# Kernel tuning notes

Hardware: AMD Instinct MI355X
Metric: run time of the kernel (lower is better)

## Reference

```python
"""Hybrid decoder block: parallel gated token mixers (short gated convolution + RWKV-7 time mixing)
merged by per-channel sigmoid gates, product-key expert retrieval (PEER) channel mixer,
Gemma-3n-style per-layer input embeddings, pre-RMSNorm, final RMSNorm.

Inputs:  x (BATCH, SEQ, D_MODEL) float32, p (DEPTH, BATCH, SEQ, PLE_DIM) float32, plus
         per-layer parameters stacked along a leading DEPTH axis.
Output:  (BATCH, SEQ, D_MODEL).
All mixing is causal: position t reads positions <= t only.
"""
import jax, jax.numpy as jnp
from jax import lax

D_MODEL = 1024
BATCH = 8
SEQ = 8192
DEPTH = 1

CONV_DIM = 512
CONV_K = 3
RWKV_HEADS = 8
RWKV_HEAD_DIM = 64
RWKV_DIM = RWKV_HEADS * RWKV_HEAD_DIM
DECAY_RANK = 64
ICLR_RANK = 64
GATE_RANK = 128
DECAY_SCALE = 0.6065306597126334
GN_EPS = 64e-5
CONV_PROJ = 3 * CONV_DIM
RWKV_PROJ = 3 * RWKV_DIM + DECAY_RANK + ICLR_RANK + GATE_RANK
GATE_PROJ = 2 * D_MODEL
IN_PROJ = CONV_PROJ + RWKV_PROJ + GATE_PROJ
PEER_HEADS = 8
PEER_NKEYS = 128
PEER_EXPERTS = PEER_NKEYS * PEER_NKEYS
PEER_QDIM = 256
PEER_HALF = PEER_QDIM // 2
PEER_TOPK = 16
PEER_TOKEN_BLOCK = 128
PLE_DIM = 256
NORM_EPS = 1e-6


def rmsnorm(x, g):
    xf = x.astype(jnp.float32)
    y = xf * lax.rsqrt(jnp.mean(xf * xf, axis=-1, keepdims=True) + NORM_EPS)
    return y.astype(x.dtype) * g


def short_conv_mixer(z, conv_w, conv_b):
    gate_b, gate_c, x_in = jnp.split(z, 3, axis=-1)
    u = gate_c * x_in
    y = lax.conv_general_dilated(u, conv_w[:, None, :], window_strides=(1,), padding=[(CONV_K - 1, 0)],
                                 dimension_numbers=('NWC', 'WIO', 'NWC'), feature_group_count=CONV_DIM)
    return gate_b * (y + conv_b)


def rwkv7_scan(r, w, k, v, kk, a):
    bsz, _, nh, nd = r.shape
    xs = tuple(jnp.moveaxis(t, 1, 0) for t in (r, w, k, v, kk, a))

    def step(S, inp):
        r_t, w_t, k_t, v_t, kk_t, a_t = inp
        s_kk = jnp.einsum('bhvk,bhk->bhv', S, kk_t)
        S = (S * w_t[:, :, None, :] - s_kk[..., None] * (kk_t * a_t)[:, :, None, :]
             + v_t[..., None] * k_t[:, :, None, :])
        return S, jnp.einsum('bhvk,bhk->bhv', S, r_t)

    s0 = jnp.zeros((bsz, nh, nd, nd), jnp.float32)
    _, ys = lax.scan(step, s0, xs)
    return jnp.moveaxis(ys, 0, 1)


def rwkv7_mixer(z, shift_mu, w0, w_up, a0, a_up, g_up, k_k, k_a, r_k, ln_g, ln_b):
    bsz, seq, _ = z.shape
    f32 = jnp.float32
    z_prev = jnp.pad(z, ((0, 0), (1, 0), (0, 0)))[:, :-1]
    z = z + shift_mu * (z_prev - z)
    r, k, v, wd, ad, gd = jnp.split(
        z, [RWKV_DIM, 2 * RWKV_DIM, 3 * RWKV_DIM, 3 * RWKV_DIM + DECAY_RANK,
            3 * RWKV_DIM + DECAY_RANK + ICLR_RANK], axis=-1)
    d = (w0 + jnp.tanh(wd) @ w_up).astype(f32)
    decay = jnp.exp(-DECAY_SCALE * jax.nn.sigmoid(d))
    a = jax.nn.sigmoid(a0 + ad @ a_up)
    g = jax.nn.sigmoid(gd) @ g_up
    heads = lambda t: t.reshape(bsz, seq, RWKV_HEADS, RWKV_HEAD_DIM).astype(f32)
    kk = heads(k * k_k)
    kk = kk * lax.rsqrt(jnp.sum(kk * kk, axis=-1, keepdims=True) + 1e-12)
    k = k * (1.0 + (a - 1.0) * k_a)
    rh, kh, vh, ah, wh = heads(r), heads(k), heads(v), heads(a), heads(decay)
    y = rwkv7_scan(rh, wh, kh, vh, kk, ah)
    mu = jnp.mean(y, axis=-1, keepdims=True)
    var = jnp.mean(jnp.square(y - mu), axis=-1, keepdims=True)
    y = ((y - mu) * lax.rsqrt(var + GN_EPS)).reshape(bsz, seq, RWKV_DIM) * ln_g + ln_b
    bonus = jnp.sum(rh * kh * r_k.astype(f32), axis=-1, keepdims=True) * vh
    y = (y + bonus.reshape(bsz, seq, RWKV_DIM)) * g
    return y.astype(z.dtype)


def peer_ffn(u, wq, subkeys, tab_u, tab_v):
    bsz, seq, dm = u.shape
    blocks = u.reshape(-1, PEER_TOKEN_BLOCK, dm)

    def one_block(xb):
        tb = xb.shape[0]
        q = (xb @ wq).reshape(tb, PEER_HEADS, 2, PEER_HALF)
        s = jnp.einsum('thcd,hcnd->thcn', q, subkeys)
        sv, si = lax.top_k(s, PEER_TOPK)
        cand_s = (sv[:, :, 0, :, None] + sv[:, :, 1, None, :]).reshape(tb, PEER_HEADS, PEER_TOPK * PEER_TOPK)
        cand_i = (si[:, :, 0, :, None] * PEER_NKEYS + si[:, :, 1, None, :]).reshape(tb, PEER_HEADS, PEER_TOPK * PEER_TOPK)
        top_s, pos = lax.top_k(cand_s, PEER_TOPK)
        idx = jnp.take_along_axis(cand_i, pos, axis=-1)
        gate = jax.nn.softmax(top_s.astype(jnp.float32), axis=-1).astype(xb.dtype)
        hid = jax.nn.gelu(jnp.einsum('td,thkd->thk', xb, tab_u[idx]))
        return jnp.einsum('thk,thkd->td', gate * hid, tab_v[idx])

    return lax.map(one_block, blocks).reshape(bsz, seq, dm)


def setup_inputs(seed: int = 0) -> dict:
    key = jax.random.key(seed)
    ks = iter(jax.random.split(key, 40))
    nrm = lambda shape, scale: jax.random.normal(next(ks), shape, jnp.float32) * scale
    L = DEPTH
    return {
        'x': nrm((BATCH, SEQ, D_MODEL), 1.0),
        'p': nrm((DEPTH, BATCH, SEQ, PLE_DIM), 1.0),
        'norm_mix_g': 1.0 + nrm((L, D_MODEL), 0.02),
        'w_in': nrm((L, D_MODEL, IN_PROJ), D_MODEL ** -0.5),
        'conv_w': nrm((L, CONV_K, CONV_DIM), CONV_K ** -0.5),
        'conv_b': nrm((L, CONV_DIM), 0.01),
        'shift_mu': jax.random.uniform(next(ks), (L, RWKV_PROJ), jnp.float32),
        'w0': nrm((L, RWKV_DIM), 0.5),
        'w_up': nrm((L, DECAY_RANK, RWKV_DIM), 0.5 * DECAY_RANK ** -0.5),
        'a0': nrm((L, RWKV_DIM), 0.5),
        'a_up': nrm((L, ICLR_RANK, RWKV_DIM), 0.5 * ICLR_RANK ** -0.5),
        'g_up': nrm((L, GATE_RANK, RWKV_DIM), GATE_RANK ** -0.5),
        'k_k': 0.85 + nrm((L, RWKV_DIM), 0.05),
        'k_a': 1.0 + nrm((L, RWKV_DIM), 0.05),
        'r_k': nrm((L, RWKV_HEADS, RWKV_HEAD_DIM), 0.1),
        'ln_x_g': 1.0 + nrm((L, RWKV_DIM), 0.02),
        'ln_x_b': nrm((L, RWKV_DIM), 0.01),
        'w_branch_a': nrm((L, CONV_DIM, D_MODEL), CONV_DIM ** -0.5),
        'w_branch_b': nrm((L, RWKV_DIM, D_MODEL), RWKV_DIM ** -0.5),
        'w_out': nrm((L, D_MODEL, D_MODEL), D_MODEL ** -0.5),
        'norm_ffn_g': 1.0 + nrm((L, D_MODEL), 0.02),
        'peer_wq': nrm((L, D_MODEL, PEER_HEADS * PEER_QDIM), D_MODEL ** -0.5),
        'peer_subkeys': nrm((L, PEER_HEADS, 2, PEER_NKEYS, PEER_HALF), PEER_HALF ** -0.5),
        'peer_u': nrm((L, PEER_EXPERTS, D_MODEL), D_MODEL ** -0.5),
        'peer_v': nrm((L, PEER_EXPERTS, D_MODEL), (PEER_HEADS * PEER_TOPK) ** -0.5),
        'norm_ple_g': 1.0 + nrm((L, D_MODEL), 0.02),
        'ple_gate_w': nrm((L, D_MODEL, D_MODEL), D_MODEL ** -0.5),
        'ple_proj_w': nrm((L, PLE_DIM, D_MODEL), PLE_DIM ** -0.5),
        'final_norm_g': 1.0 + nrm((D_MODEL,), 0.02),
    }


def reference(x, p, norm_mix_g, w_in, conv_w, conv_b, shift_mu, w0, w_up, a0, a_up, g_up,
              k_k, k_a, r_k, ln_x_g, ln_x_b, w_branch_a, w_branch_b, w_out, norm_ffn_g,
              peer_wq, peer_subkeys, peer_u, peer_v, norm_ple_g, ple_gate_w, ple_proj_w,
              final_norm_g):
    h = x
    for i in range(DEPTH):
        xn = rmsnorm(h, norm_mix_g[i])
        z = xn @ w_in[i]
        z_conv = z[..., :CONV_PROJ]
        z_rwkv = z[..., CONV_PROJ:CONV_PROJ + RWKV_PROJ]
        gate_a, gate_b = jnp.split(z[..., CONV_PROJ + RWKV_PROJ:], 2, axis=-1)
        y_a = short_conv_mixer(z_conv, conv_w[i], conv_b[i]) @ w_branch_a[i]
        y_b = rwkv7_mixer(z_rwkv, shift_mu[i], w0[i], w_up[i], a0[i], a_up[i], g_up[i],
                          k_k[i], k_a[i], r_k[i], ln_x_g[i], ln_x_b[i]) @ w_branch_b[i]
        merged = jax.nn.sigmoid(gate_a) * y_a + jax.nn.sigmoid(gate_b) * y_b
        h = h + merged @ w_out[i]
        h = h + peer_ffn(rmsnorm(h, norm_ffn_g[i]), peer_wq[i], peer_subkeys[i], peer_u[i], peer_v[i])
        ple_gate = jax.nn.sigmoid(rmsnorm(h, norm_ple_g[i]) @ ple_gate_w[i])
        h = h + ple_gate * (p[i] @ ple_proj_w[i])
    return rmsnorm(h, final_norm_g)
```

## Files before the change

### kernel.hip

```cpp
#include <hip/hip_runtime.h>
#include <hip/hip_cooperative_groups.h>
#include <cstdio>
namespace cg = cooperative_groups;

#ifndef REP_MASK
#define REP_MASK 0u
#endif

#define LAS __attribute__((address_space(3)))
typedef _Float16 h16;
typedef _Float16 h16x8 __attribute__((ext_vector_type(8)));
typedef _Float16 h16x4 __attribute__((ext_vector_type(4)));
typedef _Float16 h16x2 __attribute__((ext_vector_type(2)));
typedef float f32x4 __attribute__((ext_vector_type(4)));
typedef float f32x2 __attribute__((ext_vector_type(2)));
typedef unsigned u32x4 __attribute__((ext_vector_type(4)));
typedef short s16x2 __attribute__((ext_vector_type(2)));
typedef unsigned u32x2 __attribute__((ext_vector_type(2)));

constexpr int MTOK = 65536, DM = 1024, SEQ = 8192, NB = 8;
constexpr int NIN = 5376;
constexpr int NTHREADS = 512, NWAVES = 8, NBLK = 256;
constexpr int LDS_BYTES = 131072 + 128 + 2 * 12288;
constexpr float NORM_EPS = 1e-6f;

constexpr size_t MiB = 1u << 20;
constexpr size_t O_WIN = 0;
constexpr size_t O_WA = O_WIN + (size_t)5376 * 1024 * 2;
constexpr size_t O_WB = O_WA + 1 * MiB;
constexpr size_t O_WO = O_WB + 1 * MiB;
constexpr size_t O_WG = O_WO + 2 * MiB;
constexpr size_t O_WP = O_WG + 2 * MiB;
constexpr size_t O_WLR = O_WP + MiB / 2;
constexpr size_t O_WS = O_WLR + 3 * MiB / 4;
constexpr size_t O_U16 = O_WS + 4 * MiB;
constexpr size_t O_V16 = O_U16 + 32 * MiB;
constexpr size_t O_P16 = O_V16 + 32 * MiB;
constexpr size_t O_PART1 = O_P16 + 32 * MiB;
constexpr size_t O_PART3 = O_PART1 + 4 * MiB;
constexpr size_t O_RS1 = O_PART3 + 4 * MiB;
constexpr size_t O_RS2 = O_RS1 + MiB / 4;
constexpr size_t O_XN = O_RS2 + MiB / 4;
constexpr size_t O_ZC = O_XN + 128 * MiB;
constexpr size_t O_ZR = O_ZC + 192 * MiB;
constexpr size_t O_ZG = O_ZR + 224 * MiB;
constexpr size_t O_SS2 = O_ZG + 256 * MiB;
constexpr size_t O_USC = O_SS2 + 2 * MiB;
constexpr size_t O_VSC = O_USC + 65536;
constexpr size_t O_CTR = O_VSC + 65536;
constexpr size_t O_BAR = O_CTR + 8192;
constexpr size_t O_SST2 = O_BAR + 16384;
constexpr size_t WS_END = O_SST2 + MiB;
constexpr size_t O_U8 = O_U16;
constexpr size_t O_V8 = O_U16 + 16 * MiB;
constexpr size_t O_PART = O_ZG;
constexpr size_t O_COEF = O_ZC + 128 * MiB;
constexpr size_t O_COEFS = O_COEF + 16 * MiB;
constexpr size_t O_CA = O_XN;
constexpr size_t O_APR = O_XN + 64 * MiB;
constexpr size_t O_H1B = O_XN;
constexpr size_t O_WD = O_ZC;
constexpr size_t O_BD = O_ZC + 64 * MiB;
constexpr size_t O_GG = O_ZC + 128 * MiB;
constexpr size_t O_MERGED = O_ZC;
constexpr size_t O_H2B = O_ZC;
constexpr size_t O_Y = O_ZR + 96 * MiB;
constexpr size_t O_YB = O_ZR + 160 * MiB;
constexpr size_t O_IDX = O_ZR;
constexpr size_t O_GATE = O_ZR + 16 * MiB;
constexpr size_t O_PP = O_ZR + 64 * MiB;
constexpr size_t O_SCORES = O_ZG;

struct Args {
    const float* in[29];
    float* out;
    unsigned char* ws;
    int ph_lo, ph_hi;
};

constexpr int LDS_WAVE_TAB = 131072 + 64;
extern __shared__ __attribute__((aligned(16))) unsigned char smem[];
__device__ __forceinline__ int lane_() { return (int)__builtin_amdgcn_mbcnt_hi(~0u, __builtin_amdgcn_mbcnt_lo(~0u, 0u)); }
__device__ __forceinline__ unsigned hw_slot_() { return (unsigned)__builtin_amdgcn_s_getreg((5 << 11) | 4) & 63u; }
__device__ __forceinline__ int tid_() {
    const int w = (int)((volatile LAS unsigned char*)((LAS unsigned char*)smem + LDS_WAVE_TAB))[hw_slot_()];
    int t = __builtin_amdgcn_readfirstlane(w) * 64 + lane_(); asm volatile("" : "+v"(t)); return t;
}
__device__ __forceinline__ float sigmoidf_(float x) { return __builtin_amdgcn_rcpf(1.0f + __expf(-x)); }
template <int CTRL> __device__ __forceinline__ float dpp_(float v) { return __builtin_bit_cast(float, __builtin_amdgcn_update_dpp(0, __builtin_bit_cast(int, v), CTRL, 0xF, 0xF, true)); }
__device__ __forceinline__ float x32_(float v, int lane) { const auto r = __builtin_amdgcn_permlane32_swap(__builtin_bit_cast(unsigned, v), __builtin_bit_cast(unsigned, v), false, false); return __builtin_bit_cast(float, (lane & 32) ? r[0] : r[1]); }
__device__ __forceinline__ float x16_(float v, int lane) { const auto r = __builtin_amdgcn_permlane16_swap(__builtin_bit_cast(unsigned, v), __builtin_bit_cast(unsigned, v), false, false); return __builtin_bit_cast(float, (lane & 16) ? r[0] : r[1]); }
__device__ __forceinline__ float swap_add32(float a, float b) { asm("s_nop 1\n\tv_permlane32_swap_b32 %0, %1" : "+v"(a), "+v"(b)); return a + b; }
__device__ __forceinline__ float swap_add16(float a, float b) { asm("s_nop 1\n\tv_permlane16_swap_b32 %0, %1" : "+v"(a), "+v"(b)); return a + b; }
__device__ __forceinline__ float x8_(float v) { return dpp_<0x128>(v); }
__device__ __forceinline__ float xhm_(float v) { return dpp_<0x141>(v); }
__device__ __forceinline__ float wave_sum(float v) {
    const int lane = lane_();
    v += dpp_<0xB1>(v); v += dpp_<0x4E>(v); v += dpp_<0x141>(v); v += dpp_<0x140>(v);
    v += x16_(v, lane); v += x32_(v, lane);
    return v;
}
__device__ __forceinline__ float wave_max(float v) {
    const int lane = lane_();
    v = fmaxf(v, dpp_<0xB1>(v)); v = fmaxf(v, dpp_<0x4E>(v)); v = fmaxf(v, dpp_<0x141>(v)); v = fmaxf(v, dpp_<0x140>(v));
    v = fmaxf(v, x16_(v, lane)); v = fmaxf(v, x32_(v, lane));
    return v;
}
__device__ __forceinline__ __amdgpu_buffer_rsrc_t mkrsrc(const void* p) { return __builtin_amdgcn_make_buffer_rsrc((void*)p, 0, 0x7fffffff, 0x00020000); }
__device__ __forceinline__ h16x8 pack8(f32x4 a, f32x4 b) {
    h16x8 r;
    r[0] = (h16)a[0]; r[1] = (h16)a[1]; r[2] = (h16)a[2]; r[3] = (h16)a[3];
    r[4] = (h16)b[0]; r[5] = (h16)b[1]; r[6] = (h16)b[2]; r[7] = (h16)b[3];
    return r;
}
__device__ __forceinline__ h16x4 pack4(f32x4 a) {
    h16x4 r; r[0] = (h16)a[0]; r[1] = (h16)a[1]; r[2] = (h16)a[2]; r[3] = (h16)a[3]; return r;
}

#define XB_TMO      128
#define XB_XCNT(j)  (256  + 64 * (j))
#define XB_XSUB(j)  (1280 + 64 * (j))
#define XB_XGEN(j)  (2304 + 64 * (j))
#define XB_TOP      3328
#define XB_TOPGEN   3392
#define XCD_BAR_WORDS 3456
#define XB_SPIN_CAP (1u << 18)

__device__ __forceinline__ unsigned xb_ld(unsigned* p)              { return __hip_atomic_load(p, __ATOMIC_RELAXED, __HIP_MEMORY_SCOPE_AGENT); }
__device__ __forceinline__ unsigned xb_add(unsigned* p, unsigned v) { return __hip_atomic_fetch_add(p, v, __ATOMIC_RELAXED, __HIP_MEMORY_SCOPE_AGENT); }
__device__ __forceinline__ unsigned xb_xcc_id() { return (unsigned)__builtin_amdgcn_s_getreg((3 << 11) | 20) & 0xFu; }
#define XB_SPIN(cond, bar) do { unsigned _sp = 0; while (cond) { __builtin_amdgcn_s_sleep(1); \
    if ((++_sp & 255u) == 0u) { if (xb_ld(&(bar)[XB_TMO])) break; if (_sp > XB_SPIN_CAP) { atomicAdd(&(bar)[XB_TMO], 1u); break; } } } } while (0)

struct XcdBarrier {
    unsigned* bar; unsigned x;
    volatile LAS unsigned* st;
};

__device__ __forceinline__ XcdBarrier xcd_barrier_post(unsigned* bar, volatile LAS unsigned* st) {
    XcdBarrier b; b.bar = bar; b.x = xb_xcc_id(); b.st = st;
    if (tid_() == 0) (void)xb_add(&bar[XB_XCNT(b.x)], 1u);
    return b;
}
__device__ __forceinline__ void xcd_barrier_complete(unsigned* bar, unsigned x, unsigned& nloc, unsigned& nx) {
    const unsigned G = gridDim.x * gridDim.y * gridDim.z;
    unsigned sum, cnt, mine, sp = 0u;
    for (;;) {
        sum = 0u; cnt = 0u; mine = 0u;
#pragma unroll
        for (unsigned j = 0; j < 16; ++j) { const unsigned c = xb_ld(&bar[XB_XCNT(j)]); sum += c; cnt += (c > 0u) ? 1u : 0u; mine = (j == x) ? c : mine; }
        if (sum == G) break;
        __builtin_amdgcn_s_sleep(1);
        if ((++sp & 255u) == 0u) { if (xb_ld(&bar[XB_TMO])) break; if (sp > XB_SPIN_CAP) { atomicAdd(&bar[XB_TMO], 1u); break; } }
    }
    nloc = mine > 0u ? mine : 1u; nx = cnt > 0u ? cnt : 1u;
}

__device__ __forceinline__ void xcd_barrier(const XcdBarrier& b) {
    asm volatile("s_waitcnt vmcnt(0)" ::: "memory");
    __syncthreads();
    if (tid_() == 0) {
        unsigned* bar = b.bar;
        __builtin_amdgcn_s_waitcnt(0);
        unsigned nloc = b.st[0], nx = b.st[1];
        if (nloc == 0u) { xcd_barrier_complete(bar, b.x, nloc, nx); b.st[0] = nloc; b.st[1] = nx; }
        const unsigned old = xb_add(&bar[XB_XSUB(b.x)], 1u);
        const unsigned gen = old / nloc;
        if (old + 1u == (gen + 1u) * nloc) {
            __builtin_amdgcn_fence(__ATOMIC_RELEASE, "agent");
            asm volatile("s_waitcnt vmcnt(0)" ::: "memory");
            const unsigned og = xb_add(&bar[XB_TOP], 1u);
            const unsigned tg = og / nx;
            if (og + 1u == (tg + 1u) * nx) xb_add(&bar[XB_TOPGEN], 1u);
            else XB_SPIN(xb_ld(&bar[XB_TOPGEN]) == tg, bar);
            __builtin_amdgcn_fence(__ATOMIC_ACQUIRE, "agent");
            xb_add(&bar[XB_XGEN(b.x)], 1u);
            asm volatile("s_waitcnt vmcnt(0)" ::: "memory");
        } else {
            XB_SPIN(xb_ld(&bar[XB_XGEN(b.x)]) == gen, bar);
            __builtin_amdgcn_fence(__ATOMIC_ACQUIRE, "agent");
            asm volatile("s_waitcnt vmcnt(0)" ::: "memory");
        }
    }
    __syncthreads();
}


namespace pg8 {
constexpr int BM = 256, BK = 64, HALF = 128, HTB = HALF * BK * 2, STAGE_BYTES = 8 * HTB, NXCD = 8, WGM = 8;
__device__ __forceinline__ int lds_byte(int r, int c) { const int st = (r >> 4) * 2 + (c >> 5), rr = r & 15, cc = c & 31, ob = rr * 64 + cc * 2; return st * 1024 + (ob ^ (((ob >> 9) & 1) << 5)); }
__device__ __forceinline__ void stage_rc(int b, int& R, int& C) { const int st = b / 1024, sb = b % 1024, swz = sb ^ (((sb >> 9) & 1) << 5); R = (st >> 1) * 16 + swz / 64; C = (st & 1) * 32 + (swz % 64) / 2; }
__device__ __forceinline__ int perm32(int rho) { const int n = rho >> 4, i = rho & 15; return 8 * (i >> 2) + 4 * n + (i & 3); }

struct Unit { int pm, pn; };
struct Gemm { const h16* A; const h16* Bt; int M, N, K; const h16* A2; const h16* Bt2; };

struct StaticOrder {
    int nM, nN, nwg, G, c;
    __device__ void init(int M, int N, int G_, int c_) { nM = M / BM; nN = N / BM; nwg = nM * nN; G = G_; c = c_; }
    __device__ bool next(int i, Unit& u) const {
        const long L = (long)i * G + c; if (L >= nwg) return false;
        int wgid = (int)L; { const int q = nwg / NXCD, r = nwg % NXCD, xcd = wgid % NXCD, off = wgid / NXCD; wgid = (xcd < r ? xcd * (q + 1) : r * (q + 1) + (xcd - r) * q) + off; }
        const int nig = WGM * nN, gid = wgid / nig, fm = gid * WGM, gsz = (nM - fm) < WGM ? (nM - fm) : WGM;
        u.pm = fm + ((wgid % nig) % gsz); u.pn = (wgid % nig) / gsz; return true;
    }
};

template <class Epi>
__device__ __forceinline__ void gemm_phase(LAS unsigned char* lds, const Gemm g, const StaticOrder& S, const Epi& E) {
    const int tid = tid_(), wid = __builtin_amdgcn_readfirstlane(tid >> 6), lane = tid & 63, wr = wid >> 2, wc = wid & 3, fr = lane & 15, fq = lane >> 4;
    const int K = g.K, nt = K / BK;
    unsigned voffA[2], voffB[2];
#pragma unroll
    for (int i = 0; i < 2; ++i) { int R, C; stage_rc(tid * 16 + i * 8192, R, C); const int Rb = (R & ~31) + perm32(R & 31);
        voffA[i] = (unsigned)(R * K + C) * 2u; voffB[i] = (unsigned)(Rb * K + C) * 2u; }
    const size_t kstep = (size_t)(BK * 2);
    const size_t hstep = (size_t)HALF * K * 2;
    const size_t tstep = 2 * hstep;
    const unsigned ldsw = (unsigned)wid * 1024u;
    const int aoff = lds_byte(wr * 64 + fr, fq * 8), boff = lds_byte(wc * 32 + fr, fq * 8);
#define PG8_SA(b, h) (((b) * 2 + (h)) * HTB)
#define PG8_SB(b, h) ((4 + (b) * 2 + (h)) * HTB)
#define PG8_STAGE(bufoff, gbase, voff) do { _Pragma("unroll") for (int _i = 0; _i < 2; ++_i) \
        __builtin_amdgcn_global_load_lds((const unsigned*)((const char*)(gbase) + (voff)[_i]), (LAS unsigned*)(lds + (bufoff) + ldsw + _i * 8192), 16, 0, 0); } while (0)
#define PG8_LDA(dst, b, h) do { _Pragma("unroll") for (int m = 0; m < 4; ++m) _Pragma("unroll") for (int k = 0; k < 2; ++k) dst[m][k] = *(const LAS h16x8*)(lds + PG8_SA(b, h) + aoff + m * 2048 + k * 1024); } while (0)
#define PG8_LDB(dst, b, h) do { _Pragma("unroll") for (int n = 0; n < 2; ++n) _Pragma("unroll") for (int k = 0; k < 2; ++k) dst[n][k] = *(const LAS h16x8*)(lds + PG8_SB(b, h) + boff + n * 2048 + k * 1024); } while (0)
#define PG8_MMA(ai, bj, At, Bt) do { __builtin_amdgcn_s_setprio(1); _Pragma("unroll") for (int m = 0; m < 4; ++m) _Pragma("unroll") for (int n = 0; n < 2; ++n) _Pragma("unroll") for (int k = 0; k < 2; ++k) \
        acc[ai][bj][m][n] = __builtin_amdgcn_mfma_f32_16x16x32_f16(Bt[n][k], At[m][k], acc[ai][bj][m][n], 0, 0, 0); __builtin_amdgcn_s_setprio(0); } while (0)
#define PG8_WAIT_V(n) asm volatile("s_waitcnt vmcnt(" #n ")" ::: "memory")
#define PG8_WAIT_L(n) asm volatile("s_waitcnt lgkmcnt(" #n ")" ::: "memory")
#define PG8_BAR __builtin_amdgcn_s_barrier()
#define PG8_SCHED __builtin_amdgcn_sched_barrier(0)
    Unit cur, nxt; int ui = 0;
    constexpr bool TP = Epi::TWO_PART;
    if (!S.next(0, cur)) return;
    f32x4 acc[2][2][4][2];
#pragma unroll
    for (int a = 0; a < 2; ++a)
#pragma unroll
        for (int b = 0; b < 2; ++b)
#pragma unroll
            for (int m = 0; m < 4; ++m)
#pragma unroll
                for (int n = 0; n < 2; ++n) acc[a][b][m][n] = (f32x4){0.f, 0.f, 0.f, 0.f};
    h16x8 At[4][2], B0[2][2], B1[2][2];
    const char* cA = (const char*)g.A + (size_t)cur.pm * tstep; const char* cB = (const char*)g.Bt + (size_t)cur.pn * tstep;
    PG8_STAGE(PG8_SB(0, 0), cB, voffB); PG8_STAGE(PG8_SB(0, 1), cB + hstep, voffB); PG8_STAGE(PG8_SA(0, 0), cA, voffA); PG8_STAGE(PG8_SA(0, 1), cA + hstep, voffA);
    if (wr == 1) PG8_BAR;
    PG8_WAIT_V(2); PG8_BAR;
    PG8_STAGE(PG8_SB(1, 0), cB + kstep, voffB); PG8_STAGE(PG8_SA(1, 0), cA + kstep, voffA); PG8_STAGE(PG8_SB(1, 1), cB + hstep + kstep, voffB);
    PG8_WAIT_V(6); PG8_BAR;
    for (;;) {
        const bool has_next = TP ? (((ui + 1) & 1) ? (nxt = cur, true) : S.next((ui + 1) >> 1, nxt)) : S.next(ui + 1, nxt);
        const h16* gA_n = (TP && ((ui + 1) & 1)) ? g.A2 : g.A; const h16* gB_n = (TP && ((ui + 1) & 1)) ? g.Bt2 : g.Bt;
        const char* nA = has_next ? (const char*)gA_n + (size_t)nxt.pm * tstep : cA; const char* nB = has_next ? (const char*)gB_n + (size_t)nxt.pn * tstep : cB;
        for (int t = 0; t < nt; t += 2) {
            const bool last = (t == nt - 2);
            const char* a1 = cA + (size_t)(t + 1) * kstep;
            const char* a2 = last ? nA : cA + (size_t)(t + 2) * kstep; const char* b2 = last ? nB : cB + (size_t)(t + 2) * kstep;
            const char* a3 = a2 + kstep; const char* b3 = b2 + kstep;
            PG8_LDB(B0, 0, 0); PG8_LDB(B1, 0, 1); PG8_SCHED; PG8_LDA(At, 0, 0); PG8_STAGE(PG8_SA(1, 1), a1 + hstep, voffA);
            PG8_WAIT_V(8); PG8_WAIT_L(0); PG8_BAR; PG8_MMA(0, 0, At, B0); PG8_MMA(0, 1, At, B1); PG8_BAR; PG8_SCHED;
            PG8_LDA(At, 0, 1); PG8_STAGE(PG8_SB(0, 0), b2, voffB); PG8_STAGE(PG8_SB(0, 1), b2 + hstep, voffB); PG8_STAGE(PG8_SA(0, 0), a2, voffA);
            PG8_WAIT_V(8); PG8_WAIT_L(0); PG8_BAR; PG8_MMA(1, 0, At, B0); PG8_MMA(1, 1, At, B1); PG8_BAR; PG8_SCHED;
            PG8_LDB(B0, 1, 0); PG8_LDB(B1, 1, 1); PG8_SCHED; PG8_LDA(At, 1, 0); PG8_STAGE(PG8_SA(0, 1), a2 + hstep, voffA);
            PG8_WAIT_V(8); PG8_WAIT_L(0); PG8_BAR; PG8_MMA(0, 0, At, B0); PG8_MMA(0, 1, At, B1); PG8_BAR; PG8_SCHED;
            PG8_LDA(At, 1, 1); PG8_STAGE(PG8_SB(1, 0), b3, voffB); PG8_STAGE(PG8_SB(1, 1), b3 + hstep, voffB); PG8_STAGE(PG8_SA(1, 0), a3, voffA);
            PG8_WAIT_V(8); PG8_WAIT_L(0); PG8_BAR; PG8_MMA(1, 0, At, B0); PG8_MMA(1, 1, At, B1); PG8_BAR; PG8_SCHED;
        }
        if (wr == 0) PG8_BAR;
        if constexpr (TP) { if ((ui & 1) == 0) E.mid(acc, cur, wr, wc, fr, fq); else E(acc, cur, wr, wc, fr, fq); } else E(acc, cur, wr, wc, fr, fq);
        if (!has_next) break;
        if (!(TP && (ui & 1) == 0))
#pragma unroll
        for (int a = 0; a < 2; ++a)
#pragma unroll
            for (int b = 0; b < 2; ++b)
#pragma unroll
                for (int m = 0; m < 4; ++m)
#pragma unroll
                    for (int n = 0; n < 2; ++n) acc[a][b][m][n] = (f32x4){0.f, 0.f, 0.f, 0.f};
        cur = nxt; cA = nA; cB = nB; ++ui;
        if (wr == 1) PG8_BAR;
    }
    PG8_WAIT_V(0);
    PG8_BAR;
#undef PG8_SA
#undef PG8_SB
#undef PG8_STAGE
#undef PG8_LDA
#undef PG8_LDB
#undef PG8_MMA
#undef PG8_WAIT_V
#undef PG8_WAIT_L
#undef PG8_BAR
#undef PG8_SCHED
}
}
using pg8::Unit;
typedef const f32x4 (&AccRef)[2][2][4][2];

#define EPI_LOOP_BEGIN \
    _Pragma("unroll") for (int ai = 0; ai < 2; ++ai) _Pragma("unroll") for (int m = 0; m < 4; ++m) { \
        const int row = u.pm * 256 + ai * 128 + wr * 64 + m * 16 + fr; \
        _Pragma("unroll") for (int bj = 0; bj < 2; ++bj) { \
            const int col = u.pn * 256 + bj * 128 + wc * 32 + 8 * fq; \
            const f32x4 v0 = acc[ai][bj][m][0], v1 = acc[ai][bj][m][1];
#define EPI_LOOP_END } }

struct EpiZ {
    static constexpr bool TWO_PART = false;
    h16 *zc, *zr, *zg;
    __device__ __forceinline__ void operator()(AccRef acc, const Unit& u, int wr, int wc, int fr, int fq) const {
        const int colt = u.pn * 256; h16* base; int ld, c0;
        if (colt < 1536) { base = zc; ld = 1536; c0 = colt; } else if (colt < 3328) { base = zr; ld = 1792; c0 = colt - 1536; } else { base = zg; ld = 2048; c0 = colt - 3328; }
        EPI_LOOP_BEGIN
            *(h16x8*)(base + (size_t)row * ld + (col - colt + c0)) = pack8(v0, v1);
        EPI_LOOP_END
    }
};
struct EpiF16 {
    static constexpr bool TWO_PART = false;
    h16* O; int ld;
    __device__ __forceinline__ void operator()(AccRef acc, const Unit& u, int wr, int wc, int fr, int fq) const {
        EPI_LOOP_BEGIN
            *(h16x8*)(O + (size_t)row * ld + col) = pack8(v0, v1);
        EPI_LOOP_END
    }
};
struct EpiMerged {
    static constexpr bool TWO_PART = true;
    const h16* zg; h16* merged;
    __device__ __forceinline__ void mid(f32x4 (&acc)[2][2][4][2], const Unit& u, int wr, int wc, int fr, int fq) const {
#pragma unroll
        for (int ai = 0; ai < 2; ++ai) {
            h16x8 gav[4][2], gbv[4][2];
#pragma unroll
            for (int m = 0; m < 4; ++m) { const int row = u.pm * 256 + ai * 128 + wr * 64 + m * 16 + fr;
#pragma unroll
                for (int bj = 0; bj < 2; ++bj) { const int col = u.pn * 256 + bj * 128 + wc * 32 + 8 * fq;
                    gav[m][bj] = *(const h16x8*)(zg + (size_t)row * 2048 + col); gbv[m][bj] = *(const h16x8*)(zg + (size_t)row * 2048 + 1024 + col); } }
#pragma unroll
            for (int m = 0; m < 4; ++m)
#pragma unroll
                for (int bj = 0; bj < 2; ++bj) { const h16x8 ga = gav[m][bj], gb = gbv[m][bj];
#pragma unroll
                    for (int j = 0; j < 4; ++j) {
                        acc[ai][bj][m][0][j] *= (1.0f + __expf(-(float)gb[j])) * __builtin_amdgcn_rcpf(1.0f + __expf(-(float)ga[j]));
                        acc[ai][bj][m][1][j] *= (1.0f + __expf(-(float)gb[4 + j])) * __builtin_amdgcn_rcpf(1.0f + __expf(-(float)ga[4 + j])); } }
        }
    }
    __device__ __forceinline__ void operator()(AccRef acc, const Unit& u, int wr, int wc, int fr, int fq) const {
#pragma unroll
        for (int ai = 0; ai < 2; ++ai) {
            h16x8 gvv[4][2];
#pragma unroll
            for (int m = 0; m < 4; ++m) { const int row = u.pm * 256 + ai * 128 + wr * 64 + m * 16 + fr;
#pragma unroll
                for (int bj = 0; bj < 2; ++bj) { const int col = u.pn * 256 + bj * 128 + wc * 32 + 8 * fq; gvv[m][bj] = *(const h16x8*)(zg + (size_t)row * 2048 + 1024 + col); } }
#pragma unroll
            for (int m = 0; m < 4; ++m) { const int row = u.pm * 256 + ai * 128 + wr * 64 + m * 16 + fr;
#pragma unroll
                for (int bj = 0; bj < 2; ++bj) { const int col = u.pn * 256 + bj * 128 + wc * 32 + 8 * fq;
                    const h16x8 gv = gvv[m][bj]; const f32x4 v0 = acc[ai][bj][m][0], v1 = acc[ai][bj][m][1];
                    f32x4 o0, o1;
#pragma unroll
                    for (int j = 0; j < 4; ++j) { o0[j] = sigmoidf_((float)gv[j]) * v0[j]; o1[j] = sigmoidf_((float)gv[4 + j]) * v1[j]; }
                    *(h16x8*)(merged + (size_t)row * 1024 + col) = pack8(o0, o1); } }
        }
    }
};
struct EpiH1 {
    static constexpr bool TWO_PART = false;
    const float* x; h16* hb; float* part;
    __device__ __forceinline__ void operator()(AccRef acc, const Unit& u, int wr, int wc, int fr, int fq) const {
#pragma unroll
        for (int ai = 0; ai < 2; ++ai) {
            f32x4 xv[4][2][2];
#pragma unroll
            for (int m = 0; m < 4; ++m) { const int row = u.pm * 256 + ai * 128 + wr * 64 + m * 16 + fr;
#pragma unroll
                for (int bj = 0; bj < 2; ++bj) { const int col = u.pn * 256 + bj * 128 + wc * 32 + 8 * fq; const float* xp = x + (size_t)row * 1024 + col;
                    xv[m][bj][0] = *(const f32x4*)xp; xv[m][bj][1] = *(const f32x4*)(xp + 4); } }
#pragma unroll
            for (int m = 0; m < 4; ++m) {
                const int row = u.pm * 256 + ai * 128 + wr * 64 + m * 16 + fr; float ss = 0.f;
#pragma unroll
                for (int bj = 0; bj < 2; ++bj) {
                    const int col = u.pn * 256 + bj * 128 + wc * 32 + 8 * fq;
                    const f32x4 o0 = xv[m][bj][0] + acc[ai][bj][m][0], o1 = xv[m][bj][1] + acc[ai][bj][m][1];
                    *(h16x8*)(hb + (size_t)row * 1024 + col) = pack8(o0, o1);
                    ss += (o0[0] * o0[0] + o0[1] * o0[1]) + (o0[2] * o0[2] + o0[3] * o0[3]) + (o1[0] * o1[0] + o1[1] * o1[1]) + (o1[2] * o1[2] + o1[3] * o1[3]);
                }
                { const int ln_ = fr + 16 * fq; ss += x16_(ss, ln_); ss += x32_(ss, ln_); }
                if (fq == 0) part[(size_t)row * 16 + u.pn * 4 + wc] = ss;
            }
        }
    }
};
struct EpiGate {
    static constexpr bool TWO_PART = false;
    h16* h3b; const h16* h2b; const h16* pp; const float* rs2; float* part;
    __device__ __forceinline__ void operator()(AccRef acc, const Unit& u, int wr, int wc, int fr, int fq) const {
#pragma unroll
        for (int ai = 0; ai < 2; ++ai) {
            float rsv[4]; h16x8 hvv[4][2], pvv[4][2];
            { f32x4 sav[4], sbv[4];
#pragma unroll
              for (int m = 0; m < 4; ++m) { const int row = u.pm * 256 + ai * 128 + wr * 64 + m * 16 + fr; sav[m] = *(const f32x4*)(rs2 + (size_t)row * 8); sbv[m] = *(const f32x4*)(rs2 + (size_t)row * 8 + 4); }
#pragma unroll
              for (int m = 0; m < 4; ++m) { const f32x4 sa = sav[m], sb = sbv[m]; rsv[m] = rsqrtf(((sa[0] + sa[1]) + (sa[2] + sa[3]) + (sb[0] + sb[1]) + (sb[2] + sb[3])) * (1.f / 1024.f) + NORM_EPS); } }
#pragma unroll
            for (int m = 0; m < 4; ++m) { const int row = u.pm * 256 + ai * 128 + wr * 64 + m * 16 + fr;
#pragma unroll
                for (int bj = 0; bj < 2; ++bj) { const int col = u.pn * 256 + bj * 128 + wc * 32 + 8 * fq;
                    hvv[m][bj] = *(const h16x8*)(h2b + (size_t)row * 1024 + col); pvv[m][bj] = *(const h16x8*)(pp + (size_t)row * 1024 + col); } }
#pragma unroll
            for (int m = 0; m < 4; ++m) {
                const int row = u.pm * 256 + ai * 128 + wr * 64 + m * 16 + fr; float ss = 0.f;
                const float rs = rsv[m];
#pragma unroll
                for (int bj = 0; bj < 2; ++bj) {
                    const int col = u.pn * 256 + bj * 128 + wc * 32 + 8 * fq;
                    const h16x8 hv = hvv[m][bj];
                    f32x4 o0 = (f32x4){(float)hv[0], (float)hv[1], (float)hv[2], (float)hv[3]}, o1 = (f32x4){(float)hv[4], (float)hv[5], (float)hv[6], (float)hv[7]};
                    const h16x8 pv = pvv[m][bj];
                    const f32x4 v0 = acc[ai][bj][m][0], v1 = acc[ai][bj][m][1];
#pragma unroll
                    for (int j = 0; j < 4; ++j) { o0[j] += sigmoidf_(rs * v0[j]) * (float)pv[j]; o1[j] += sigmoidf_(rs * v1[j]) * (float)pv[4 + j]; }
                    *(h16x8*)(h3b + (size_t)row * 1024 + col) = pack8(o0, o1);
                    ss += (o0[0] * o0[0] + o0[1] * o0[1]) + (o0[2] * o0[2] + o0[3] * o0[3]) + (o1[0] * o1[0] + o1[1] * o1[1]) + (o1[2] * o1[2] + o1[3] * o1[3]);
                }
                { const int ln_ = fr + 16 * fq; ss += x16_(ss, ln_); ss += x32_(ss, ln_); }
                if (fq == 0) part[(size_t)row * 16 + u.pn * 4 + wc] = ss;
            }
        }
    }
};

__device__ __forceinline__ void tr_item(const float* W, int N, const float* g, h16* WT, int ldk, int koff, int k0, int n0, LAS float* scr, int lane) {
#pragma unroll 8
    for (int i = 0; i < 32; ++i) { const int kk = 2 * i + (lane >> 5); float v = W[(size_t)(k0 + kk) * N + n0 + (lane & 31)]; if (g) v *= g[k0 + kk]; scr[kk * 33 + (lane & 31)] = v; }
    asm volatile("s_waitcnt lgkmcnt(0)" ::: "memory");
    const int c = lane & 7;
#pragma unroll
    for (int j = 0; j < 4; ++j) { const int n = (lane >> 3) + 8 * j; const LAS float* s = scr + (8 * c) * 33 + n;
        h16x8 o;
#pragma unroll
        for (int e = 0; e < 8; ++e) o[e] = (h16)s[e * 33];
        *(h16x8*)(WT + (size_t)(n0 + n) * ldk + koff + k0 + 8 * c) = o; }
    asm volatile("s_waitcnt lgkmcnt(0)" ::: "memory");
}
struct TrJob { const float* W; const float* g; h16* WT; int K, N, ldk, koff; };

__device__ __forceinline__ void phase_prep(const Args& a, LAS unsigned char* lds) {
    const int tid = tid_(), lane = tid & 63, wave = tid >> 6;
    const int gw = blockIdx.x * NWAVES + wave, NGW = gridDim.x * NWAVES;
    unsigned char* ws = a.ws;
    {
        LAS float* scr = (LAS float*)(lds + wave * 8704);
        TrJob jobs[9] = {
            {a.in[3], a.in[2], (h16*)(ws + O_WIN), 1024, NIN, 1024, 0},
            {a.in[17], nullptr, (h16*)(ws + O_WA), 512, 1024, 512, 0},
            {a.in[18], nullptr, (h16*)(ws + O_WB), 512, 1024, 512, 0},
            {a.in[19], nullptr, (h16*)(ws + O_WO), 1024, 1024, 1024, 0},
            {a.in[26], a.in[25], (h16*)(ws + O_WG), 1024, 1024, 1024, 0},
            {a.in[27], nullptr, (h16*)(ws + O_WP), 256, 1024, 256, 0},
            {a.in[8], nullptr, (h16*)(ws + O_WLR), 64, 512, 256, 0},
            {a.in[10], nullptr, (h16*)(ws + O_WLR) + (size_t)512 * 256, 64, 512, 256, 64},
            {a.in[11], nullptr, (h16*)(ws + O_WLR) + (size_t)1024 * 256, 128, 512, 256, 128},
        };
        int base = 0;
#pragma unroll
        for (int j = 0; j < 9; ++j) {
            const TrJob J = jobs[j]; const int nnb = J.N / 32, items = (J.K / 64) * nnb;
            int first = gw - (base % NGW); if (first < 0) first += NGW;
            for (int r = first; r < items; r += NGW) tr_item(J.W, J.N, J.g, J.WT, J.ldk, J.koff, (r / nnb) * 64, (r % nnb) * 32, scr, lane);
            base += items;
        }
        h16* wlr = (h16*)(ws + O_WLR);
        for (int i = blockIdx.x * NTHREADS + tid; i < 1536 * 256 / 8; i += gridDim.x * NTHREADS) {
            const int n = (i * 8) / 256, k = (i * 8) % 256; const int blk = n / 512;
            const bool inblk = (blk == 0) ? (k < 64) : (blk == 1) ? (k >= 64 && k < 128) : (k >= 128);
            if (!inblk) { h16x8 z; for (int e = 0; e < 8; ++e) z[e] = (h16)0.f; *(h16x8*)(wlr + (size_t)i * 8) = z; }
        }
    }
    __syncthreads();
    {
        LAS float* LA = (LAS float*)lds;
        LAS float* LB = (LAS float*)(lds + 64 * 129 * 4);
        const float* wq = a.in[21]; const float* sk = a.in[22]; const float* gf = a.in[20];
        h16* wst = (h16*)(ws + O_WS);
        for (int it = blockIdx.x; it < 256; it += gridDim.x) {
            const int g16 = it >> 4, k0 = (it & 15) * 64;
            for (int i = tid; i < 64 * 128; i += NTHREADS) { const int k = i >> 7, d = i & 127; LA[k * 129 + d] = wq[(size_t)(k0 + k) * 2048 + g16 * 128 + d] * gf[k0 + k]; }
            for (int i = tid; i < 128 * 128; i += NTHREADS) { const int n = i >> 7, d = i & 127; LB[n * 129 + d] = sk[((size_t)g16 * 128 + n) * 128 + d]; }
            __syncthreads();
            const int n = tid & 127, kg = tid >> 7;
            float o[16];
#pragma unroll
            for (int j = 0; j < 16; ++j) o[j] = 0.f;
            for (int d = 0; d < 128; ++d) { const float b = LB[n * 129 + d];
#pragma unroll
                for (int j = 0; j < 16; ++j) o[j] += LA[(kg * 16 + j) * 129 + d] * b; }
            h16x8 o0, o1;
#pragma unroll
            for (int j = 0; j < 8; ++j) { o0[j] = (h16)o[j]; o1[j] = (h16)o[8 + j]; }
            h16* dst = wst + (size_t)(g16 * 128 + n) * 1024 + k0 + kg * 16;
            *(h16x8*)dst = o0; *(h16x8*)(dst + 8) = o1;
            __syncthreads();
        }
    }
    {
        const float* gf = a.in[20];
        f32x4 g4[4];
#pragma unroll
        for (int j = 0; j < 4; ++j) g4[j] = *(const f32x4*)(gf + 16 * lane + 4 * j);
        for (int r = gw; r < 2 * 16384; r += NGW) {
            const int tb = r >> 14, e = r & 16383;
            const float* src = (tb ? a.in[24] : a.in[23]) + (size_t)e * 1024 + 16 * lane;
            f32x4 v[4]; float mx = 0.f;
#pragma unroll
            for (int j = 0; j < 4; ++j) { v[j] = *(const f32x4*)(src + 4 * j); if (!tb) v[j] = v[j] * g4[j];
#pragma unroll
                for (int c = 0; c < 4; ++c) mx = fmaxf(mx, fabsf(v[j][c])); }
            mx = wave_max(mx);
            mx = fmaxf(mx, 1e-30f);
            const float sc = 127.0f / mx;
            u32x4 q;
#pragma unroll
            for (int j = 0; j < 4; ++j) {
                const int i0 = __float2int_rn(v[j][0] * sc), i1 = __float2int_rn(v[j][1] * sc), i2 = __float2int_rn(v[j][2] * sc), i3 = __float2int_rn(v[j][3] * sc);
                q[j] = (unsigned)(i0 & 0xff) | ((unsigned)(i1 & 0xff) << 8) | ((unsigned)(i2 & 0xff) << 16) | ((unsigned)i3 << 24); }
            unsigned char* dst = ws + (tb ? O_V8 : O_U8) + ((size_t)(lane >> 3) * 16384 + e) * 128 + 16 * (lane & 7);
            *(u32x4*)dst = q;
            if (lane == 0) ((float*)(ws + (tb ? O_VSC : O_USC)))[e] = mx * (1.0f / 127.0f);
        }
        if (blockIdx.x == 0 && tid < 32) ((unsigned*)(ws + O_CTR))[tid * 64] = 0u;
        const f32x4* pp = (const f32x4*)a.in[1]; h16x4* dp = (h16x4*)(ws + O_P16);
        const int np4 = MTOK * 256 / 4;
        { const int st = gridDim.x * NTHREADS;
          for (int i = blockIdx.x * NTHREADS + tid; i < np4; i += 4 * st) {
            f32x4 pv[4];
#pragma unroll
            for (int q = 0; q < 4; ++q) if (i + q * st < np4) pv[q] = pp[i + q * st];
#pragma unroll
            for (int q = 0; q < 4; ++q) if (i + q * st < np4) dp[i + q * st] = pack4(pv[q]); } }
    }
    {
        const float* x = a.in[0]; h16* xn = (h16*)(ws + O_XN);
        for (int rq = gw; rq < MTOK; rq += 4 * NGW) {
            f32x4 v[4][4];
#pragma unroll
            for (int q = 0; q < 4; ++q) { const int r = rq + q * NGW; if (r < MTOK) { const f32x4* xr = (const f32x4*)(x + (size_t)r * 1024) + lane;
#pragma unroll
                for (int j = 0; j < 4; ++j) v[q][j] = xr[64 * j]; } }
#pragma unroll
            for (int q = 0; q < 4; ++q) { const int r = rq + q * NGW; if (r < MTOK) { float s = 0.f;
#pragma unroll
                for (int j = 0; j < 4; ++j) s += (v[q][j][0] * v[q][j][0] + v[q][j][1] * v[q][j][1]) + (v[q][j][2] * v[q][j][2] + v[q][j][3] * v[q][j][3]);
                const float rs = rsqrtf(wave_sum(s) * (1.f / 1024.f) + NORM_EPS);
                h16x4* o = (h16x4*)(xn + (size_t)r * 1024) + lane;
#pragma unroll
                for (int j = 0; j < 4; ++j) o[64 * j] = pack4(v[q][j] * rs); } }
        }
    }
}

__device__ __forceinline__ void phase_conv(const Args& a) {
    const int tid = tid_(), lane = tid & 63, wave = tid >> 6;
    const int gw = blockIdx.x * NWAVES + wave, NGW = gridDim.x * NWAVES;
    const h16* zc = (const h16*)(a.ws + O_ZC); h16* ca = (h16*)(a.ws + O_CA);
    const float* cw = a.in[4]; const float* cb = a.in[5];
    float w0[8], w1[8], w2[8], bb[8];
#pragma unroll
    for (int j = 0; j < 8; ++j) { const int c = lane * 8 + j; w0[j] = cw[c]; w1[j] = cw[512 + c]; w2[j] = cw[1024 + c]; bb[j] = cb[c]; }
    for (int run = gw; run < MTOK / 32; run += NGW) {
        const int t0 = run * 32;
        float u1[8], u2[8];
        if ((t0 % SEQ) == 0) {
#pragma unroll
            for (int j = 0; j < 8; ++j) { u1[j] = 0.f; u2[j] = 0.f; }
        } else {
            const h16x8 c1 = *(const h16x8*)(zc + (size_t)(t0 - 1) * 1536 + 512 + lane * 8), x1 = *(const h16x8*)(zc + (size_t)(t0 - 1) * 1536 + 1024 + lane * 8);
            const h16x8 c2 = *(const h16x8*)(zc + (size_t)(t0 - 2) * 1536 + 512 + lane * 8), x2 = *(const h16x8*)(zc + (size_t)(t0 - 2) * 1536 + 1024 + lane * 8);
#pragma unroll
            for (int j = 0; j < 8; ++j) { u1[j] = (float)c1[j] * (float)x1[j]; u2[j] = (float)c2[j] * (float)x2[j]; }
        }
#define CV_LOAD(GB, GC, XI, TB) do { _Pragma("unroll") for (int q = 0; q < 4; ++q) { const h16* zrow = zc + (size_t)((TB) + q) * 1536 + lane * 8; GB[q] = *(const h16x8*)zrow; GC[q] = *(const h16x8*)(zrow + 512); XI[q] = *(const h16x8*)(zrow + 1024); } } while (0)
#define CV_COMP(GB, GC, XI, TB) do { _Pragma("unroll") for (int q = 0; q < 4; ++q) { const int t = (TB) + q; const h16x8 gb = GB[q], gc = GC[q], xi = XI[q]; \
                h16x8 o; \
                _Pragma("unroll") for (int j = 0; j < 8; ++j) { const float u0 = (float)gc[j] * (float)xi[j]; \
                    const float y = w0[j] * u2[j] + w1[j] * u1[j] + w2[j] * u0 + bb[j]; \
                    o[j] = (h16)((float)gb[j] * y); u2[j] = u1[j]; u1[j] = u0; } \
                *(h16x8*)(ca + (size_t)t * 512 + lane * 8) = o; } } while (0)
        h16x8 gbA[4], gcA[4], xiA[4], gbB[4], gcB[4], xiB[4];
        CV_LOAD(gbA, gcA, xiA, t0);
        for (int tb = t0; tb < t0 + 32; tb += 8) {
            CV_LOAD(gbB, gcB, xiB, tb + 4);
            CV_COMP(gbA, gcA, xiA, tb);
            if (tb + 8 < t0 + 32) CV_LOAD(gbA, gcA, xiA, tb + 8);
            CV_COMP(gbB, gcB, xiB, tb + 4);
        }
#undef CV_LOAD
#undef CV_COMP
    }
}


__device__ __forceinline__ float tanhf_(float x) { return 1.0f - 2.0f * __builtin_amdgcn_rcpf(1.0f + __expf(2.0f * x)); }
__device__ __forceinline__ void phase_rwkv_prep(const Args& a) {
    const int tid = tid_(), lane = tid & 63, wave = tid >> 6;
    const int gw = blockIdx.x * NWAVES + wave, NGW = gridDim.x * NWAVES;
    const h16* zr = (const h16*)(a.ws + O_ZR);
    h16* R = (h16*)a.out; h16* KS = R + (size_t)MTOK * 512; h16* V = KS + (size_t)MTOK * 512; h16* KK = V + (size_t)MTOK * 512;
    h16* APR = (h16*)(a.ws + O_APR);
    const float* mu = a.in[6]; const float* k_k = a.in[12];
    float mr[8], mk[8], mv[8], mt[8], kk8[8];
#pragma unroll
    for (int j = 0; j < 8; ++j) { const int c = lane * 8 + j; mr[j] = mu[c]; mk[j] = mu[512 + c]; mv[j] = mu[1024 + c]; mt[j] = mu[1536 + (c & 255)]; kk8[j] = k_k[c]; }
    for (int run = gw; run < MTOK / 32; run += NGW) {
        const int t0 = run * 32;
        float pr[8], pk[8], pv[8], pt[8];
        if ((t0 % SEQ) == 0) {
#pragma unroll
            for (int j = 0; j < 8; ++j) { pr[j] = 0.f; pk[j] = 0.f; pv[j] = 0.f; pt[j] = 0.f; }
        } else {
            const h16* zp = zr + (size_t)(t0 - 1) * 1792 + lane * 8;
            const h16x8 a0 = *(const h16x8*)zp, a1 = *(const h16x8*)(zp + 512), a2 = *(const h16x8*)(zp + 1024), a3 = *(const h16x8*)(zr + (size_t)(t0 - 1) * 1792 + 1536 + (lane & 31) * 8);
#pragma unroll
            for (int j = 0; j < 8; ++j) { pr[j] = (float)a0[j]; pk[j] = (float)a1[j]; pv[j] = (float)a2[j]; pt[j] = (float)a3[j]; }
        }
#define RP_LOAD(A0, A1, A2, A3, TB) do { _Pragma("unroll") for (int q = 0; q < 2; ++q) { const h16* zp = zr + (size_t)((TB) + q) * 1792 + lane * 8; \
                A0[q] = *(const h16x8*)zp; A1[q] = *(const h16x8*)(zp + 512); A2[q] = *(const h16x8*)(zp + 1024); A3[q] = *(const h16x8*)(zr + (size_t)((TB) + q) * 1792 + 1536 + (lane & 31) * 8); } } while (0)
#define RP_COMP(A0, A1, A2, A3, TB) do { _Pragma("unroll") for (int q = 0; q < 2; ++q) { const int t = (TB) + q; const h16x8 a0 = A0[q], a1 = A1[q], a2 = A2[q], a3 = A3[q]; \
            h16x8 orr, ok, ov, okk, ot; float kr[8]; float ss = 0.f; \
            _Pragma("unroll") for (int j = 0; j < 8; ++j) { \
                const float zr_ = (float)a0[j], zk_ = (float)a1[j], zv_ = (float)a2[j], zt_ = (float)a3[j]; \
                const float r = zr_ + mr[j] * (pr[j] - zr_), k = zk_ + mk[j] * (pk[j] - zk_), v = zv_ + mv[j] * (pv[j] - zv_), tl = zt_ + mt[j] * (pt[j] - zt_); \
                pr[j] = zr_; pk[j] = zk_; pv[j] = zv_; pt[j] = zt_; \
                orr[j] = (h16)r; ok[j] = (h16)k; ov[j] = (h16)v; \
                kr[j] = k * kk8[j]; ss += kr[j] * kr[j]; \
                  \
                const float rc = __builtin_amdgcn_rcpf(1.0f + __expf(tsc * tl)); \
                const float tv = (lane < 8) ? (1.0f - 2.0f * rc) : (lane < 16) ? tl : rc; \
                ot[j] = (h16)tv; \
            } \
            ss += dpp_<0xB1>(ss); ss += dpp_<0x4E>(ss); ss += xhm_(ss);     \
            const float rn = rsqrtf(ss + 1e-12f); \
            _Pragma("unroll") for (int j = 0; j < 8; ++j) okk[j] = (h16)(kr[j] * rn); \
            const size_t o = (size_t)t * 512 + lane * 8; \
            *(h16x8*)(R + o) = orr; *(h16x8*)(KS + o) = ok; *(h16x8*)(V + o) = ov; *(h16x8*)(KK + o) = okk; \
            if (lane < 32) *(h16x8*)(APR + (size_t)t * 256 + lane * 8) = ot; } } while (0)
        const float tsc = (lane < 8) ? 2.0f : -1.0f;
        h16x8 a0A[2], a1A[2], a2A[2], a3A[2], a0B[2], a1B[2], a2B[2], a3B[2];
        RP_LOAD(a0A, a1A, a2A, a3A, t0);
        for (int tb = t0; tb < t0 + 32; tb += 4) {
            RP_LOAD(a0B, a1B, a2B, a3B, tb + 2);
            RP_COMP(a0A, a1A, a2A, a3A, tb);
            if (tb + 4 < t0 + 32) RP_LOAD(a0A, a1A, a2A, a3A, tb + 4);
            RP_COMP(a0B, a1B, a2B, a3B, tb + 2);
        }
#undef RP_LOAD
#undef RP_COMP
    }
}

struct EpiLR {
    static constexpr bool TWO_PART = false;
    const float *w0, *a0, *k_a; h16 *WD, *KS, *BD, *GG; const h16* KK;
    __device__ __forceinline__ void operator()(AccRef acc, const Unit& u, int wr, int wc, int fr, int fq) const {
        const int part = u.pn >> 1;
        EPI_LOOP_BEGIN
            const int c = col - part * 512; const size_t o = (size_t)row * 512 + c;
            if (part == 0) {
                const f32x4 b0 = *(const f32x4*)(w0 + c), b1 = *(const f32x4*)(w0 + c + 4); f32x4 o0, o1;
#pragma unroll
                for (int j = 0; j < 4; ++j) { o0[j] = __expf(-0.6065306597126334f * sigmoidf_(b0[j] + v0[j])); o1[j] = __expf(-0.6065306597126334f * sigmoidf_(b1[j] + v1[j])); }
                *(h16x8*)(WD + o) = pack8(o0, o1);
            } else if (part == 1) {
                const f32x4 b0 = *(const f32x4*)(a0 + c), b1 = *(const f32x4*)(a0 + c + 4), ka0 = *(const f32x4*)(k_a + c), ka1 = *(const f32x4*)(k_a + c + 4);
                const h16x8 ks = *(const h16x8*)(KS + o), kk = *(const h16x8*)(KK + o); f32x4 k0, k1, bb0, bb1;
#pragma unroll
                for (int j = 0; j < 4; ++j) { const float aa0 = sigmoidf_(b0[j] + v0[j]), aa1 = sigmoidf_(b1[j] + v1[j]);
                    k0[j] = (float)ks[j] * (1.0f + (aa0 - 1.0f) * ka0[j]); k1[j] = (float)ks[4 + j] * (1.0f + (aa1 - 1.0f) * ka1[j]);
                    bb0[j] = aa0 * (float)kk[j]; bb1[j] = aa1 * (float)kk[4 + j]; }
                *(h16x8*)(KS + o) = pack8(k0, k1); *(h16x8*)(BD + o) = pack8(bb0, bb1);
            } else {
                *(h16x8*)(GG + o) = pack8(v0, v1);
            }
        EPI_LOOP_END
    }
};

constexpr size_t O_VTB = O_ZR;
constexpr size_t O_BON = O_ZR + 64 * MiB;
constexpr int UT_WAVE_LDS = 15360;
typedef float f32x16 __attribute__((ext_vector_type(16)));
__device__ __forceinline__ size_t ut_ov(int j, int s) { return (size_t)(j >> 2) * 512 + (j & 3) * 16 + s; }
constexpr int UT_SEG = 8, UT_SEGB = SEQ / 16 / UT_SEG;
__device__ __forceinline__ void phase_ut_pre(const Args& a, LAS unsigned char* lds, int seg, int gw, int NGW) {
    const int tid = tid_(), lane = tid & 63, wave = tid >> 6;
    LAS unsigned char* Lb = lds + wave * UT_WAVE_LDS;
    LAS h16* YX = (LAS h16*)Lb;
    LAS float* GT = (LAS float*)(Lb + 9216);
    LAS float* TM = (LAS float*)(Lb + 13824);
    h16* R = (h16*)a.out; h16* KS = R + (size_t)MTOK * 512; h16* V = KS + (size_t)MTOK * 512; h16* KK = V + (size_t)MTOK * 512;
    h16* WD = (h16*)(a.ws + O_WD); h16* BD = (h16*)(a.ws + O_BD);
    h16* VTB = (h16*)(a.ws + O_VTB); float* BON = (float*)(a.ws + O_BON);
    for (int wi = gw; wi < 32768 / UT_SEG; wi += NGW) {
        const int bh = ((((wi / (UT_SEGB * 8)) * (SEQ / 16)) + seg * UT_SEGB + ((wi % (UT_SEGB * 8)) >> 3)) << 3) | (wi & 7);
        int ln = lane; asm volatile("" : "+v"(ln)); const int r16 = ln & 15;
        const int h = bh & 7, nb = bh >> 3; const size_t tok0 = (size_t)nb * 16; const size_t e0 = tok0 * 512 + h * 64;
        const float rk = a.in[14][h * 64 + lane];
        {
            h16x8 stg[12];
#pragma unroll
            for (int j = 0; j < 12; ++j) { const int ar = j >> 1, row = (lane >> 3) + 8 * (j & 1);
                const h16* base = (ar == 0) ? WD : (ar == 1) ? KK : (ar == 2) ? BD : (ar == 3) ? KS : (ar == 4) ? R : V;
                stg[j] = *(const h16x8*)(base + e0 + (size_t)row * 512 + (lane & 7) * 8); }
#pragma unroll
            for (int j = 0; j < 12; ++j) *(LAS h16x8*)((LAS h16*)Lb + ((j >> 1) * 16 + (lane >> 3) + 8 * (j & 1)) * 64 + (lane & 7) * 8) = stg[j];
            asm volatile("s_waitcnt lgkmcnt(0)" ::: "memory");
        }
        float w[16], kk[16], bb[16], kx[16], rr[16]; h16x8 vt0, vt1;
        { const LAS h16* IN = (const LAS h16*)Lb;
#pragma unroll
        for (int t = 0; t < 16; ++t) { w[t] = (float)IN[t * 64 + lane]; kk[t] = (float)IN[(16 + t) * 64 + lane]; bb[t] = (float)IN[(32 + t) * 64 + lane]; kx[t] = (float)IN[(48 + t) * 64 + lane]; rr[t] = (float)IN[(64 + t) * 64 + lane];
            if (t < 8) vt0[t] = IN[(80 + t) * 64 + lane]; else vt1[t - 8] = IN[(80 + t) * 64 + lane]; } }
        asm volatile("s_waitcnt lgkmcnt(0)" ::: "memory");
        { h16* vp = VTB + (size_t)bh * 1024 + lane * 16; *(h16x8*)vp = vt0; *(h16x8*)(vp + 8) = vt1; }
        {
            float q8[8], q4[4], q2[2];
#pragma unroll
            for (int i = 0; i < 8; ++i) q8[i] = swap_add32(rr[i] * kx[i] * rk, rr[i + 8] * kx[i + 8] * rk);
#pragma unroll
            for (int i = 0; i < 4; ++i) q4[i] = swap_add16(q8[i], q8[i + 4]);
#pragma unroll
            for (int i = 0; i < 2; ++i) { const float keep = (ln & 8) ? q4[i + 2] : q4[i], send = (ln & 8) ? q4[i] : q4[i + 2]; q2[i] = keep + x8_(send); }
            const float keep = (ln & 4) ? q2[1] : q2[0], send = (ln & 4) ? q2[0] : q2[1];
            float bonv = keep + xhm_(send);
            bonv += dpp_<0xB1>(bonv); bonv += dpp_<0x4E>(bonv);
            if ((lane & 3) == 0) BON[(tok0 + (lane >> 2)) * 8 + h] = bonv;
        }
        float Lt[16]; { float Lc = 0.f;
#pragma unroll
            for (int t = 0; t < 16; ++t) { Lc += __logf(w[t]); Lt[t] = Lc; } }
        const float Lref = Lt[7];
        float btil[16]; h16x8 kt0, kt1;
        LAS h16* OS = (LAS h16*)(Lb + 9216);
#pragma unroll
        for (int t = 0; t < 16; ++t) {
            const float Lp = t ? Lt[t - 1] : 0.f;
            const float ka = kk[t] * __expf(Lp - Lref), rt = rr[t] * __expf(Lt[t] - Lref), e2 = __expf(Lref - Lt[t]), bt = bb[t] * e2, kt = kx[t] * e2;
            YX[t * 72 + lane] = (h16)ka; YX[(16 + t) * 72 + lane] = (h16)rt; YX[(32 + t) * 72 + lane] = (h16)kt; YX[(48 + t) * 72 + lane] = (h16)bt;
            btil[t] = bt;
            OS[t * 64 + lane] = (h16)(kk[t] * __expf(Lp)); OS[(16 + t) * 64 + lane] = (h16)(rr[t] * __expf(Lt[t]));
            const float ktp = kx[t] * __expf(Lt[15] - Lt[t]);
            if (t < 8) kt0[t] = (h16)ktp; else kt1[t - 8] = (h16)ktp;
        }
        const float post = __expf(Lt[15] - Lref), w16 = __expf(Lt[15]);
        { h16* kp = KS + e0 + ut_ov(lane, 0); *(h16x8*)kp = kt0; *(h16x8*)(kp + 8) = kt1; }
        asm volatile("s_waitcnt lgkmcnt(0)" ::: "memory");
#pragma unroll
        for (int j = 0; j < 4; ++j) { const int row = (lane >> 3) + 8 * (j & 1); const h16x8 o8 = *(const LAS h16x8*)(OS + ((j >> 1) * 16 + row) * 64 + (lane & 7) * 8);
            *(h16x8*)(((j >> 1) ? R : KK) + e0 + (size_t)row * 512 + (lane & 7) * 8) = o8; }
        asm volatile("s_waitcnt lgkmcnt(0)" ::: "memory");
        f32x16 acc;
#pragma unroll
        for (int i = 0; i < 16; ++i) acc[i] = 0.f;
#pragma unroll
        for (int ks = 0; ks < 4; ++ks) {
            const h16x8 af = *(const LAS h16x8*)(YX + (lane & 31) * 72 + 8 * (lane >> 5) + 16 * ks), bf = *(const LAS h16x8*)(YX + (32 + (lane & 31)) * 72 + 8 * (lane >> 5) + 16 * ks);
            acc = __builtin_amdgcn_mfma_f32_32x32x16_f16(af, bf, acc, 0, 0, 0);
        }
#pragma unroll
        for (int i = 0; i < 16; ++i) GT[((i & 3) + 8 * (i >> 2) + 4 * (lane >> 5)) * 36 + (lane & 31)] = acc[i];
        asm volatile("s_waitcnt lgkmcnt(0)" ::: "memory");
        float T[16];
#pragma unroll
        for (int t = 0; t < 16; ++t) { float v = (r16 == t) ? 1.f : 0.f;
#pragma unroll
            for (int s2 = 0; s2 < t; ++s2) v -= T[s2] * GT[t * 36 + 16 + s2];
            T[t] = v; }
#pragma unroll
        for (int t = 0; t < 16; ++t) TM[r16 * 20 + t] = T[t];
        asm volatile("s_waitcnt lgkmcnt(0)" ::: "memory");
        float bcol[16];
#pragma unroll
        for (int s2 = 0; s2 < 16; ++s2) bcol[s2] = (s2 <= r16) ? GT[(16 + r16) * 36 + 16 + s2] : 0.f;
        h16x8 tb0, tb1, tp0, tp1;
#pragma unroll
        for (int r = 0; r < 16; ++r) { float s0 = 0.f, s1 = 0.f;
#pragma unroll
            for (int s2 = r; s2 < 16; ++s2) { const float tv = TM[r * 20 + s2]; s0 += tv * btil[s2]; s1 += tv * bcol[s2]; }
            s0 *= post;
            if (r < 8) { tb0[r] = (h16)s0; tp0[r] = (h16)s1; } else { tb1[r - 8] = (h16)s0; tp1[r - 8] = (h16)s1; } }
        { h16* bp = BD + e0 + ut_ov(lane, 0); *(h16x8*)bp = tb0; *(h16x8*)(bp + 8) = tb1; }
        if (lane < 16) {
            h16x8 a0, a1, p0, p1;
#pragma unroll
            for (int s2 = 0; s2 < 16; ++s2) { const float av = (s2 < ln) ? GT[ln * 36 + s2] : 0.f, pv = (s2 <= ln) ? GT[(16 + ln) * 36 + s2] : 0.f;
                if (s2 < 8) { a0[s2] = (h16)av; p0[s2] = (h16)pv; } else { a1[s2 - 8] = (h16)av; p1[s2 - 8] = (h16)pv; } }
            h16* ap = WD + e0 + (size_t)(lane >> 2) * 512 + (lane & 3) * 16;
            *(h16x8*)ap = a0; *(h16x8*)(ap + 8) = a1;
            *(h16x8*)(ap + 4 * 512) = p0; *(h16x8*)(ap + 4 * 512 + 8) = p1;
            *(h16x8*)(ap + 8 * 512) = tp0; *(h16x8*)(ap + 8 * 512 + 8) = tp1;
        }
        (WD + e0 + (size_t)12 * 512)[lane] = (h16)w16;
        asm volatile("s_waitcnt lgkmcnt(0)" ::: "memory");
    }
}
struct UtOps { u32x2 ka[2][2], rt[2][2], kt[4], tb[4], at, apt, tp, vb, w16[4]; };
struct UtRes { __amdgpu_buffer_rsrc_t kk, r, ks, bd, wd, vt, y; };
__device__ __forceinline__ void ut_load(UtOps& o, const UtRes& R, int so, unsigned offK, unsigned offT, unsigned offV, unsigned offF) {
#pragma unroll
    for (int ks = 0; ks < 2; ++ks)
#pragma unroll
        for (int p = 0; p < 2; ++p) { o.ka[ks][p] = __builtin_amdgcn_raw_buffer_load_b64(R.kk, offK + 64u * ks + 32u * p, so, 0); o.rt[ks][p] = __builtin_amdgcn_raw_buffer_load_b64(R.r, offK + 64u * ks + 32u * p, so, 0); }
#pragma unroll
    for (int kt = 0; kt < 4; ++kt) { o.kt[kt] = __builtin_amdgcn_raw_buffer_load_b64(R.ks, offT + 4096u * kt, so, 0); o.tb[kt] = __builtin_amdgcn_raw_buffer_load_b64(R.bd, offT + 4096u * kt, so, 0); }
    o.at = __builtin_amdgcn_raw_buffer_load_b64(R.wd, offT, so, 0); o.apt = __builtin_amdgcn_raw_buffer_load_b64(R.wd, offT + 4096u, so, 0); o.tp = __builtin_amdgcn_raw_buffer_load_b64(R.wd, offT + 8192u, so, 0);
    o.vb = __builtin_amdgcn_raw_buffer_load_b64(R.vt, offV, so, 0);
#pragma unroll
    for (int kt = 0; kt < 4; ++kt) o.w16[kt] = __builtin_amdgcn_raw_buffer_load_b64(R.wd, offF + 12u * 1024u + 32u * kt, so, 0);
}
__device__ __forceinline__ f32x4 h4f(u32x2 v) { const h16x4 h = __builtin_bit_cast(h16x4, v); return (f32x4){(float)h[0], (float)h[1], (float)h[2], (float)h[3]}; }
__device__ __forceinline__ h16x8 cat8(u32x2 lo, u32x2 hi) { u32x4 r; r[0] = lo[0]; r[1] = lo[1]; r[2] = hi[0]; r[3] = hi[1]; return __builtin_bit_cast(h16x8, r); }
__device__ __forceinline__ void ut_block(const UtOps& o, f32x4 (&S)[4], const UtRes& R, unsigned offY, int so) {
    const f32x4 zf = (f32x4){0.f, 0.f, 0.f, 0.f}; const u32x2 zu = (u32x2){0u, 0u};
    const h16x8 sb0 = pack8(S[0], S[1]), sb1 = pack8(S[2], S[3]);
    const h16x8 vb = cat8(o.vb, zu);
    f32x4 x1 = zf, y = zf;
    x1 = __builtin_amdgcn_mfma_f32_16x16x32_f16(cat8(o.ka[0][0], o.ka[0][1]), sb0, x1, 0, 0, 0); y = __builtin_amdgcn_mfma_f32_16x16x32_f16(cat8(o.rt[0][0], o.rt[0][1]), sb0, y, 0, 0, 0);
    x1 = __builtin_amdgcn_mfma_f32_16x16x32_f16(cat8(o.ka[1][0], o.ka[1][1]), sb1, x1, 0, 0, 0); y = __builtin_amdgcn_mfma_f32_16x16x32_f16(cat8(o.rt[1][0], o.rt[1][1]), sb1, y, 0, 0, 0);
    x1 = __builtin_amdgcn_mfma_f32_16x16x32_f16(cat8(o.at, zu), vb, x1, 0, 0, 0); y = __builtin_amdgcn_mfma_f32_16x16x32_f16(cat8(o.apt, zu), vb, y, 0, 0, 0);
    f32x4 St[4];
#pragma unroll
    for (int kt = 0; kt < 4; ++kt) St[kt] = __builtin_amdgcn_mfma_f32_16x16x32_f16(cat8(o.kt[kt], zu), vb, S[kt] * h4f(o.w16[kt]), 0, 0, 0);
    const h16x8 xb = pack8(-x1, zf);
    y = __builtin_amdgcn_mfma_f32_16x16x32_f16(cat8(o.tp, zu), xb, y, 0, 0, 0);
#pragma unroll
    for (int kt = 0; kt < 4; ++kt) S[kt] = __builtin_amdgcn_mfma_f32_16x16x32_f16(cat8(o.tb[kt], zu), xb, St[kt], 0, 0, 0);
#pragma unroll
    for (int rg = 0; rg < 4; ++rg) { const h16 hv = (h16)y[rg]; __builtin_amdgcn_raw_buffer_store_b16(__builtin_bit_cast(unsigned short, hv), R.y, offY + 1024u * rg, so, 0); }
}
constexpr int UT_RING = 4;
static_assert(UT_SEGB % 4 == 0, "the loader rotates four operand sets");
__device__ __forceinline__ LAS unsigned char* ut_slot(LAS unsigned char* lds, unsigned s) { return lds + (s < 2u ? 64u + s * 12288u : 131072u + 128u + (s - 2u) * 12288u); }
#define UT_FIELDS(F) F(0, ka[0][0]) F(1, ka[0][1]) F(2, ka[1][0]) F(3, ka[1][1]) F(4, rt[0][0]) F(5, rt[0][1]) F(6, rt[1][0]) F(7, rt[1][1]) F(8, kt[0]) F(9, kt[1]) F(10, kt[2]) F(11, kt[3]) \
    F(12, tb[0]) F(13, tb[1]) F(14, tb[2]) F(15, tb[3]) F(16, at) F(17, apt) F(18, tp) F(19, vb) F(20, w16[0]) F(21, w16[1]) F(22, w16[2]) F(23, w16[3])
__device__ __forceinline__ void ut_put(const UtOps& o, LAS unsigned char* sl, int lane) {
    LAS u32x2* p = (LAS u32x2*)(sl + lane * 8);
#define UT_F(i, f) p[(i) * 64] = o.f;
    UT_FIELDS(UT_F)
#undef UT_F
}
__device__ __forceinline__ void ut_get(UtOps& o, const LAS unsigned char* sl, int lane) {
    const LAS u32x2* p = (const LAS u32x2*)(sl + lane * 8);
#define UT_F(i, f) o.f = p[(i) * 64];
    UT_FIELDS(UT_F)
#undef UT_F
}
__device__ __forceinline__ void phase_ut_seq(const Args& a, LAS unsigned char* lds, int seg) {
    const int tid = tid_(), lane = tid & 63, wave = tid >> 6, fr = lane & 15, fq = lane >> 4;
    if (wave > 1) return;
    volatile LAS unsigned* prodp = (volatile LAS unsigned*)(lds + 131072 + 32);
    volatile LAS unsigned* consp = (volatile LAS unsigned*)(lds + 131072 + 48);
    unsigned base = wave ? *prodp : *consp;
    const int nb0 = seg * UT_SEGB;
    for (int item = blockIdx.x; item < 256; item += gridDim.x, base += UT_SEGB) {
        const int h = item & 7, q = item >> 3, g = q & 3, b = q >> 2;
        const size_t e0 = ((size_t)b * SEQ * 512 + h * 64) * 2 + (size_t)nb0 * 16384;
        const char* Rb = (const char*)a.out + e0; const char* KSb = Rb + (size_t)MTOK * 1024; const char* KKb = Rb + (size_t)3 * MTOK * 1024;
        const char* WDb = (const char*)(a.ws + O_WD) + e0; const char* BDb = (const char*)(a.ws + O_BD) + e0;
        const char* VTb = (const char*)(a.ws + O_VTB) + ((size_t)b * (SEQ / 16) * 8 + h) * 2048 + (size_t)nb0 * 16384;
        const unsigned offK = (unsigned)(fr * 1024 + 8 * fq), offT = (unsigned)((fr >> 2) * 512 + (fr & 3) * 16 + 4 * fq) * 2u, offV = (unsigned)((16 * g + fr) * 16 + 4 * fq) * 2u, offF = (unsigned)fq * 8u,
                       offY = (unsigned)((4 * fq) * 512 + 16 * g + fr) * 2u;
        UtRes RS; RS.kk = mkrsrc(KKb); RS.r = mkrsrc(Rb); RS.ks = mkrsrc(KSb); RS.bd = mkrsrc(BDb); RS.wd = mkrsrc(WDb); RS.vt = mkrsrc(VTb);
        RS.y = mkrsrc((const char*)(a.ws + O_Y) + e0);
#define UT_LD(o, nn) ut_load(o, RS, ((nn) < UT_SEGB ? (nn) : UT_SEGB - 1) * 16384, offK, offT, offV, offF)
        if (wave == 1) {
#define UT_PUT(o, nn) do { const unsigned gc = base + (unsigned)(nn); int guard = 0; \
                while ((int)(gc - *consp) >= UT_RING && ++guard < (1 << 24)) __builtin_amdgcn_s_sleep(1); \
                asm volatile("" ::: "memory"); ut_put(o, ut_slot(lds, gc % UT_RING), lane); \
                asm volatile("s_waitcnt lgkmcnt(0)" ::: "memory"); if (lane == 0) *prodp = gc + 1u; } while (0)
            UtOps l0, l1, l2, l3;
            UT_LD(l0, 0); UT_LD(l1, 1); UT_LD(l2, 2); UT_LD(l3, 3);
#pragma unroll 1
            for (int n = 0; n < UT_SEGB; n += 4) {
                UT_PUT(l0, n);     UT_LD(l0, n + 4);
                UT_PUT(l1, n + 1); UT_LD(l1, n + 5);
                UT_PUT(l2, n + 2); UT_LD(l2, n + 6);
                UT_PUT(l3, n + 3); UT_LD(l3, n + 7);
            }
#undef UT_PUT
            continue;
        }
        f32x4* sst = (f32x4*)(a.ws + O_SST2) + ((size_t)item * 64 + lane) * 4;
        f32x4 S[4];
#pragma unroll
        for (int kt = 0; kt < 4; ++kt) S[kt] = seg ? sst[kt] : (f32x4){0.f, 0.f, 0.f, 0.f};
#define UT_GET(o, nn) do { const unsigned gc = base + (unsigned)(nn); int guard = 0; \
            while ((int)(*prodp - gc) < 1 && ++guard < (1 << 24)) __builtin_amdgcn_s_sleep(0); \
            asm volatile("" ::: "memory"); ut_get(o, ut_slot(lds, gc % UT_RING), lane); } while (0)
#define UT_DONE(nn) do { asm volatile("s_waitcnt lgkmcnt(0)" ::: "memory"); if (lane == 0) *consp = base + (unsigned)(nn) + 1u; } while (0)
        UtOps oa, ob;
        UT_GET(oa, 0);
#pragma unroll 1
        for (int n = 0; n < UT_SEGB; n += 2) {
            UT_DONE(n);     UT_GET(ob, n + 1);                          ut_block(oa, S, RS, offY, n * 16384);
            UT_DONE(n + 1); if (n + 2 < UT_SEGB) UT_GET(oa, n + 2);     ut_block(ob, S, RS, offY, (n + 1) * 16384);
        }
#undef UT_GET
#undef UT_DONE
#undef UT_LD
#pragma unroll
        for (int kt = 0; kt < 4; ++kt) sst[kt] = S[kt];
    }
}
__device__ __forceinline__ void phase_ut_step(const Args& a, LAS unsigned char* lds, int st) {
    const int wave = tid_() >> 6;
    if (st >= 1 && wave <= 1) { phase_ut_seq(a, lds, st - 1); return; }
    if (st < UT_SEG) { if (st == 0) phase_ut_pre(a, lds, st, blockIdx.x * NWAVES + wave, gridDim.x * NWAVES); else phase_ut_pre(a, lds, st, blockIdx.x * 6 + (wave - 2), gridDim.x * 6); }
}

__device__ __forceinline__ void phase_rwkv_post(const Args& a) {
    const int tid = tid_(), lane = tid & 63, wave = tid >> 6;
    const int gw = blockIdx.x * NWAVES + wave, NGW = gridDim.x * NWAVES;
    const h16* V = (const h16*)a.out + (size_t)2 * MTOK * 512;
    const h16* GG = (const h16*)(a.ws + O_GG); const h16* Y = (const h16*)(a.ws + O_Y); h16* YB = (h16*)(a.ws + O_YB); const float* BON = (const float*)(a.ws + O_BON);
    float lg[8], lb[8];
#pragma unroll
    for (int j = 0; j < 8; ++j) { const int c = lane * 8 + j; lg[j] = a.in[15][c]; lb[j] = a.in[16][c]; }
    for (int tq = gw; tq < MTOK; tq += 4 * NGW) {
        h16x8 y8v[4], v8v[4], g8v[4]; float bsv[4];
#pragma unroll
        for (int q = 0; q < 4; ++q) { const int t = tq + q * NGW; if (t < MTOK) { const size_t o = (size_t)t * 512 + lane * 8;
            y8v[q] = *(const h16x8*)(Y + o); v8v[q] = *(const h16x8*)(V + o); g8v[q] = *(const h16x8*)(GG + o); bsv[q] = BON[(size_t)t * 8 + (lane >> 3)]; } }
#pragma unroll
        for (int q = 0; q < 4; ++q) { const int t = tq + q * NGW; if (t < MTOK) { const size_t o = (size_t)t * 512 + lane * 8;
            const h16x8 y8 = y8v[q], v8 = v8v[q], g8 = g8v[q]; const float bs = bsv[q];
            float y[8]; float sm = 0.f;
#pragma unroll
            for (int j = 0; j < 8; ++j) { y[j] = (float)y8[j]; sm += y[j]; }
            sm += dpp_<0xB1>(sm); sm += dpp_<0x4E>(sm); sm += dpp_<0x141>(sm);
            const float mean = sm * (1.f / 64.f); float vs = 0.f;
#pragma unroll
            for (int j = 0; j < 8; ++j) { y[j] -= mean; vs += y[j] * y[j]; }
            vs += dpp_<0xB1>(vs); vs += dpp_<0x4E>(vs); vs += dpp_<0x141>(vs);
            const float rstd = rsqrtf(vs * (1.f / 64.f) + 64e-5f);
            h16x8 ov;
#pragma unroll
            for (int j = 0; j < 8; ++j) ov[j] = (h16)((y[j] * rstd * lg[j] + lb[j] + bs * (float)v8[j]) * (float)g8[j]);
            *(h16x8*)(YB + o) = ov; } }
    }
}

__device__ __forceinline__ void ins16(unsigned (&L)[16], unsigned x) {
#pragma unroll
    for (int j = 0; j < 16; ++j) { const unsigned hi = L[j] > x ? L[j] : x; x = L[j] > x ? x : L[j]; L[j] = hi; }
}
#define TK_CE(a, b) do { const unsigned hi_ = (a) > (b) ? (a) : (b); (b) = (a) > (b) ? (b) : (a); (a) = hi_; } while (0)
__device__ __forceinline__ void sort16_desc(unsigned (&v)[16]) {
#pragma unroll
    for (int p = 1; p < 16; p <<= 1)
#pragma unroll
        for (int k = p; k >= 1; k >>= 1)
#pragma unroll
            for (int j = k % p; j + k < 16; j += 2 * k)
#pragma unroll
                for (int i = 0; i < k; ++i) if (i + j + k < 16 && (i + j) / (2 * p) == (i + j + k) / (2 * p)) TK_CE(v[i + j], v[i + j + k]);
}
__device__ __forceinline__ void merge_top16(unsigned (&t)[16], const unsigned (&g)[16]) {
#pragma unroll
    for (int i = 0; i < 16; ++i) t[i] = t[i] > g[15 - i] ? t[i] : g[15 - i];
#pragma unroll
    for (int j = 8; j > 0; j >>= 1)
#pragma unroll
        for (int i = 0; i < 16; ++i) { const int l = i ^ j; if (l > i) TK_CE(t[i], t[l]); }
}
__device__ __forceinline__ unsigned ord32(float f) { const unsigned u = __float_as_uint(f); return (u & 0x80000000u) ? ~u : (u | 0x80000000u); }
__device__ __forceinline__ float unord32(unsigned k) { return __uint_as_float((k & 0x80000000u) ? (k & 0x7fffffffu) : ~k); }
__device__ __forceinline__ void phase_topk(const Args& a, LAS unsigned char* lds) {
    const int tid = tid_();
    const h16* SC = (const h16*)(a.ws + O_SCORES);
    const float* part = (const float*)(a.ws + O_PART1);
    unsigned short* IDX = (unsigned short*)(a.ws + O_IDX); float* GATE = (float*)(a.ws + O_GATE); float* RS1 = (float*)(a.ws + O_RS1);
    LAS unsigned char* LI = lds;
    for (int task = blockIdx.x * NTHREADS + tid; task < MTOK * 8; task += gridDim.x * NTHREADS) {
        const int t = task >> 3, h = task & 7;
        float ssq = 0.f;
#pragma unroll
        for (int j = 0; j < 4; ++j) { const f32x4 p4 = *(const f32x4*)(part + (size_t)t * 16 + 4 * j); ssq += (p4[0] + p4[1]) + (p4[2] + p4[3]); }
        const float rs = rsqrtf(ssq * (1.f / 1024.f) + NORM_EPS);
        if (h == 0) RS1[t] = rs;
        float sv[2][16];
#pragma unroll
        for (int c = 0; c < 2; ++c) {
            unsigned L[16];
#pragma unroll
            for (int j = 0; j < 16; ++j) L[j] = 0u;
            const h16* row = SC + (size_t)t * 2048 + h * 256 + c * 128;
#pragma unroll 1
            for (int ln = 0; ln < 2; ++ln) {
                u32x4 raw[8];
#pragma unroll
                for (int k = 0; k < 8; ++k) raw[k] = *(const u32x4*)(row + ln * 64 + k * 8);
#pragma unroll
                for (int g4 = 0; g4 < 4; ++g4) {
                    unsigned Gk[16];
#pragma unroll
                    for (int hh = 0; hh < 2; ++hh) { const u32x4 w4 = raw[2 * g4 + hh];
#pragma unroll
                        for (int d = 0; d < 4; ++d) {
                            const unsigned w = w4[d];
                            const unsigned sf = __builtin_bit_cast(unsigned, __builtin_bit_cast(s16x2, w) >> 15);
                            const unsigned o = w ^ (sf | 0x80008000u);
                            const int p0 = ln * 64 + g4 * 16 + hh * 8 + 2 * d;
                            Gk[hh * 8 + 2 * d] = (o << 16) | (unsigned)(127 - p0); Gk[hh * 8 + 2 * d + 1] = (o & 0xffff0000u) | (unsigned)(126 - p0); } }
                    sort16_desc(Gk);
                    merge_top16(L, Gk);
                }
            }
#pragma unroll
            for (int j = 0; j < 16; ++j) {
                const unsigned o16 = L[j] >> 16; const unsigned bits = (o16 & 0x8000u) ? (o16 & 0x7fffu) : (~o16 & 0xffffu);
                union { unsigned short u; h16 f; } cv; cv.u = (unsigned short)bits; sv[c][j] = (float)cv.f;
                LI[(c * 16 + j) * 512 + tid] = (unsigned char)(127u - (L[j] & 127u));
            }
        }
        unsigned L[16], G1[16], G2[16], X0 = 0u, X1 = 0u;
        { int cnt = 0;
#pragma unroll
          for (int i = 0; i < 16; ++i)
#pragma unroll
            for (int j = 0; j < 16; ++j) if ((i + 1) * (j + 1) <= 16) {
                const unsigned key = (ord32(sv[0][i] + sv[1][j]) & ~255u) | (unsigned)(255 - (i * 16 + j));
                if (cnt < 16) L[cnt] = key; else if (cnt < 32) G1[cnt - 16] = key; else if (cnt < 48) G2[cnt - 32] = key; else if (cnt == 48) X0 = key; else X1 = key;
                ++cnt; } }
        sort16_desc(L); sort16_desc(G1); sort16_desc(G2); merge_top16(L, G1); merge_top16(L, G2);
        { TK_CE(X0, X1); unsigned G3[16];
#pragma unroll
          for (int j = 0; j < 16; ++j) G3[j] = 0u;
          G3[0] = X0; G3[1] = X1; merge_top16(L, G3); }
        float e[16]; float den = 0.f; const float mx = unord32(L[0] & ~255u) * rs;
        unsigned short id[16];
#pragma unroll
        for (int k = 0; k < 16; ++k) {
            const float v = unord32(L[k] & ~255u) * rs; e[k] = __expf(v - mx); den += e[k];
            const unsigned pos = 255u - (L[k] & 255u); const unsigned i = pos >> 4, j = pos & 15u;
            id[k] = (unsigned short)((unsigned)LI[i * 512 + tid] * 128u + (unsigned)LI[(16 + j) * 512 + tid]);
        }
        const float inv = __builtin_amdgcn_rcpf(den);
        u32x4 i0, i1;
        i0[0] = id[0] | (id[1] << 16); i0[1] = id[2] | (id[3] << 16); i0[2] = id[4] | (id[5] << 16); i0[3] = id[6] | (id[7] << 16);
        i1[0] = id[8] | (id[9] << 16); i1[1] = id[10] | (id[11] << 16); i1[2] = id[12] | (id[13] << 16); i1[3] = id[14] | (id[15] << 16);
        u32x4* ip = (u32x4*)(IDX + (size_t)task * 16); ip[0] = i0; ip[1] = i1;
        f32x4* gp = (f32x4*)(GATE + (size_t)task * 16);
#pragma unroll
        for (int k4 = 0; k4 < 4; ++k4) gp[k4] = (f32x4){e[4 * k4] * inv, e[4 * k4 + 1] * inv, e[4 * k4 + 2] * inv, e[4 * k4 + 3] * inv};
    }
}

__device__ __forceinline__ float gelu_tanh(float x) { const float u = 0.7978845608028654f * (x + 0.044715f * x * x * x); return 0.5f * x * (1.0f + tanhf_(u)); }
__device__ __forceinline__ unsigned xcc_id() { return (unsigned)__builtin_amdgcn_s_getreg((3 << 11) | 20) & 7u; }
constexpr bool GA_C16 = false;
constexpr int GA_TC = 8, GA_NCH = MTOK / GA_TC;
__device__ __forceinline__ void dec16(const u32x4 q, float (&o)[16]) {
#pragma unroll
    for (int w = 0; w < 4; ++w) { const f32x2 lo = __builtin_amdgcn_cvt_pk_f32_fp8((int)q[w], false), hi = __builtin_amdgcn_cvt_pk_f32_fp8((int)q[w], true);
        o[4 * w] = lo[0]; o[4 * w + 1] = lo[1]; o[4 * w + 2] = hi[0]; o[4 * w + 3] = hi[1]; }
}
__device__ __forceinline__ void dec16p(const u32x4 q, f32x2 (&o)[8]) {
#pragma unroll
    for (int w = 0; w < 4; ++w) { o[2 * w] = __builtin_amdgcn_cvt_pk_f32_fp8((int)q[w], false); o[2 * w + 1] = __builtin_amdgcn_cvt_pk_f32_fp8((int)q[w], true); }
}
struct GIdx { u32x4 a, b; };
__device__ __forceinline__ GIdx g_ldidx(__amdgpu_buffer_rsrc_t IDX, int t, int r8) { GIdx r; r.a = __builtin_amdgcn_raw_buffer_load_b128(IDX, 32 * r8, t * 256, 0); r.b = __builtin_amdgcn_raw_buffer_load_b128(IDX, 32 * r8 + 16, t * 256, 0); return r; }
__device__ __forceinline__ void g_quant(u32x4 xa_, u32x4 xb_, u32x4& xq, float& xs) {
    const h16x8 xa = __builtin_bit_cast(h16x8, xa_), xb = __builtin_bit_cast(h16x8, xb_);
    float x[16]; float mx = 0.f;
#pragma unroll
    for (int k = 0; k < 8; ++k) { x[k] = (float)xa[k]; x[8 + k] = (float)xb[k]; mx = fmaxf(mx, fmaxf(fabsf(x[k]), fabsf(x[8 + k]))); }
    mx = fmaxf(mx, dpp_<0xB1>(mx)); mx = fmaxf(mx, dpp_<0x4E>(mx)); mx = fmaxf(mx, dpp_<0x141>(mx));
    mx = fmaxf(mx, 1e-20f);
    const float inv = 127.0f * __builtin_amdgcn_rcpf(mx); xs = mx * (1.0f / 127.0f);
#pragma unroll
    for (int w = 0; w < 4; ++w) { const int i0 = __float2int_rn(x[4 * w] * inv), i1 = __float2int_rn(x[4 * w + 1] * inv), i2 = __float2int_rn(x[4 * w + 2] * inv), i3 = __float2int_rn(x[4 * w + 3] * inv);
        xq[w] = (unsigned)(i0 & 0xff) | ((unsigned)(i1 & 0xff) << 8) | ((unsigned)(i2 & 0xff) << 16) | ((unsigned)i3 << 24); }
}
__device__ __forceinline__ void g_issue8(const unsigned char* TBs, unsigned lo, const u32x4 ix, u32x4 (&q)[8]) {
#pragma unroll
    for (int i = 0; i < 8; ++i) { const unsigned w = ix[i >> 1]; const unsigned e = (i & 1) ? (w >> 16) : (w & 0xffffu); q[i] = *(const u32x4*)(TBs + (e * 128u + lo)); }
}
struct GSide { u32x4 a, b, c, d; };
template <int PH> __device__ __forceinline__ GSide g_ldside(__amdgpu_buffer_rsrc_t SD, __amdgpu_buffer_rsrc_t HR, int t, int j, int m, int r8) {
    GSide r;
    if (PH == 0) { r.a = __builtin_amdgcn_raw_buffer_load_b128(SD, 32 * m, t * 2048 + 256 * j, 0); r.b = __builtin_amdgcn_raw_buffer_load_b128(SD, 32 * m + 16, t * 2048 + 256 * j, 0); r.c = r.a; r.d = r.b; }
    else { r.a = __builtin_amdgcn_raw_buffer_load_b128(SD, 32 * r8, t * 256, 0); r.b = __builtin_amdgcn_raw_buffer_load_b128(SD, 32 * r8 + 16, t * 256, 0);
           r.c = (u32x4){__builtin_amdgcn_raw_buffer_load_b32(SD, 4 * r8, (int)(O_COEFS - O_COEF) + t * 32, 0), 0u, 0u, 0u}; r.d = r.c;
           r.d[0] = __builtin_amdgcn_raw_buffer_load_b32(HR, (128 * j + 16 * m + 2 * r8) * 2, t * 2048, 0); }
    return r;
}
template <int PH, int HALF> __device__ __forceinline__ void g_half(u32x4 (&q)[8], const GSide& sd, float (&pa)[16], int (&ah)[16], int (&al)[16]) {
    if (PH == 0) {
#pragma unroll
        for (int i = 0; i < 8; ++i) { int acc = 0;
#pragma unroll
            for (int w = 0; w < 4; ++w) acc = __builtin_amdgcn_sdot4((int)q[i][w], (int)sd.a[w], acc, false);
            pa[8 * HALF + i] = (float)acc; }
    } else {
#pragma unroll
        for (int g = 0; g < 2; ++g) {
            const int ch = (int)sd.a[2 * HALF + g], cl = (int)sd.b[2 * HALF + g];
#pragma unroll
            for (int w = 0; w < 4; ++w) {
                const unsigned a0 = q[4 * g][w], a1 = q[4 * g + 1][w], a2 = q[4 * g + 2][w], a3 = q[4 * g + 3][w];
                const unsigned t01l = __builtin_amdgcn_perm(a1, a0, 0x05010400u), t01h = __builtin_amdgcn_perm(a1, a0, 0x07030602u);
                const unsigned t23l = __builtin_amdgcn_perm(a3, a2, 0x05010400u), t23h = __builtin_amdgcn_perm(a3, a2, 0x07030602u);
                const unsigned o0 = __builtin_amdgcn_perm(t23l, t01l, 0x05040100u), o1 = __builtin_amdgcn_perm(t23l, t01l, 0x07060302u);
                const unsigned o2 = __builtin_amdgcn_perm(t23h, t01h, 0x05040100u), o3 = __builtin_amdgcn_perm(t23h, t01h, 0x07060302u);
                ah[4 * w] = __builtin_amdgcn_sdot4((int)o0, ch, ah[4 * w], false);         if (GA_C16) al[4 * w] = __builtin_amdgcn_sdot4((int)o0, cl, al[4 * w], false);
                ah[4 * w + 1] = __builtin_amdgcn_sdot4((int)o1, ch, ah[4 * w + 1], false); if (GA_C16) al[4 * w + 1] = __builtin_amdgcn_sdot4((int)o1, cl, al[4 * w + 1], false);
                ah[4 * w + 2] = __builtin_amdgcn_sdot4((int)o2, ch, ah[4 * w + 2], false); if (GA_C16) al[4 * w + 2] = __builtin_amdgcn_sdot4((int)o2, cl, al[4 * w + 2], false);
                ah[4 * w + 3] = __builtin_amdgcn_sdot4((int)o3, ch, ah[4 * w + 3], false); if (GA_C16) al[4 * w + 3] = __builtin_amdgcn_sdot4((int)o3, cl, al[4 * w + 3], false);
            }
        }
    }
}
template <int PH> __device__ __forceinline__ void g_finish(const Args& a, __amdgpu_buffer_rsrc_t PRT, int t, int j, int lane, float (&p)[16], float xs, unsigned hpre) {
    const int m = lane & 7, r8 = lane >> 3;
    float q8[8], q4[4], q2[2];
    if (PH == 0) {
#pragma unroll
        for (int i = 0; i < 8; ++i) { const float keep = (lane & 4) ? p[i + 8] : p[i], send = (lane & 4) ? p[i] : p[i + 8]; q8[i] = keep + xhm_(send); }
#pragma unroll
        for (int i = 0; i < 4; ++i) { const float keep = (lane & 2) ? q8[i + 4] : q8[i], send = (lane & 2) ? q8[i] : q8[i + 4]; q4[i] = keep + dpp_<0x4E>(send); }
#pragma unroll
        for (int i = 0; i < 2; ++i) { const float keep = (lane & 1) ? q4[i + 2] : q4[i], send = (lane & 1) ? q4[i] : q4[i + 2]; q2[i] = keep + dpp_<0xB1>(send); }
        { const h16x2 pv = (h16x2){(h16)(q2[0] * xs), (h16)(q2[1] * xs)}; __builtin_amdgcn_raw_buffer_store_b32(__builtin_bit_cast(unsigned, pv), PRT, (16 * r8 + 2 * m) * 2, (j * MTOK + t) * 256, 0); }
    } else {
#pragma unroll
        for (int i = 0; i < 8; ++i) q8[i] = swap_add32(p[i], p[i + 8]);
#pragma unroll
        for (int i = 0; i < 4; ++i) q4[i] = swap_add16(q8[i], q8[i + 4]);
#pragma unroll
        for (int i = 0; i < 2; ++i) { const float keep = (lane & 8) ? q4[i + 2] : q4[i], send = (lane & 8) ? q4[i] : q4[i + 2]; q2[i] = keep + x8_(send); }
        const int col = 128 * j + 16 * m + 2 * r8;
        const h16x2 h1v = __builtin_bit_cast(h16x2, hpre);
        const f32x2 hv = (f32x2){(float)h1v[0] + q2[0], (float)h1v[1] + q2[1]};
        *(h16x2*)((h16*)(a.ws + O_H2B) + (size_t)t * 1024 + col) = (h16x2){(h16)hv[0], (h16)hv[1]};
        const float ss = wave_sum(hv[0] * hv[0] + hv[1] * hv[1]);
        if (lane == 0) ((float*)(a.ws + O_SS2))[(size_t)t * 8 + j] = ss;
    }
}
template <int PH>
__device__ __forceinline__ void phase_gather(const Args& a, int cset) {
    const int tid = tid_(), lane = tid & 63, m = lane & 7, r8 = lane >> 3;
    unsigned* ctr = (unsigned*)(a.ws + O_CTR) + cset * 8 * 64;
    const __amdgpu_buffer_rsrc_t IDX = mkrsrc(a.ws + O_IDX), SDR = mkrsrc(a.ws + (PH ? O_COEF : O_H1B)), PRT = mkrsrc(a.ws + O_PART), HR = mkrsrc(a.ws + O_H1B);
    const unsigned j0 = xcc_id();
    for (unsigned dj = 0; dj < 8; ++dj) {
        const unsigned j = (j0 + dj) & 7u;
        const unsigned char* TB = a.ws + (PH ? O_V8 : O_U8) + (size_t)j * 16384 * 128; const unsigned lo16 = 16u * (unsigned)m;
        unsigned c = 0; if (lane == 0) c = __hip_atomic_fetch_add(ctr + j * 64, 1u, __ATOMIC_RELAXED, __HIP_MEMORY_SCOPE_AGENT);
        c = (unsigned)__builtin_amdgcn_readfirstlane((int)c);
        if (c >= (unsigned)GA_NCH) continue;
        u32x4 qa[8], qb[8]; GSide sd, sn; GIdx ix, ixn;
        { const int t0 = c * GA_TC; ix = g_ldidx(IDX, t0, r8); g_issue8(TB, lo16, ix.a, qa); sd = g_ldside<PH>(SDR, HR, t0, j, m, r8); }
        for (;;) {
            const int t0 = c * GA_TC;
            unsigned cnv = 0; if (lane == 0) cnv = __hip_atomic_fetch_add(ctr + j * 64, 1u, __ATOMIC_RELAXED, __HIP_MEMORY_SCOPE_AGENT);
            unsigned cn = (unsigned)GA_NCH; int tnf = t0 + GA_TC - 1;
#define G_TOKEN(IXC, SDC, IXN, SNN, TI, TN) { \
                const int t = t0 + (TI), tn = (TN); \
                g_issue8(TB, lo16, IXC.b, qb); IXN = g_ldidx(IDX, tn, r8); SNN = g_ldside<PH>(SDR, HR, tn, j, m, r8); \
                float p[16]; int ah[16], al[16]; \
                if (PH == 1) { _Pragma("unroll") for (int k = 0; k < 16; ++k) { ah[k] = 0; al[k] = 0; } } \
                float xs = 1.f; \
                if (PH == 0) { u32x4 xq; g_quant(SDC.a, SDC.b, xq, xs); SDC.a = xq; } \
                if (PH == 0) __builtin_amdgcn_sched_barrier(0);     \
                g_half<PH, 0>(qa, SDC, p, ah, al); \
                if (PH == 0) __builtin_amdgcn_sched_barrier(0); \
                g_issue8(TB, lo16, IXN.a, qa); \
                if (PH == 0) __builtin_amdgcn_sched_barrier(0);     \
                g_half<PH, 1>(qb, SDC, p, ah, al); \
                if (PH == 1) { const float cs = __uint_as_float(SDC.c[0]); _Pragma("unroll") for (int k = 0; k < 16; ++k) p[k] = (float)(GA_C16 ? ((ah[k] << 8) + al[k]) : ah[k]) * cs; }     \
                g_finish<PH>(a, PRT, t, j, lane, p, xs, SDC.d[0]); }
#pragma unroll 1
            for (int ti = 0; ti < GA_TC; ti += 2) {
                if (ti == GA_TC - 2) { cn = (unsigned)__builtin_amdgcn_readfirstlane((int)cnv); if (cn < (unsigned)GA_NCH) tnf = (int)cn * GA_TC; }
                G_TOKEN(ix, sd, ixn, sn, ti, t + 1) G_TOKEN(ixn, sn, ix, sd, ti + 1, (ti + 2 < GA_TC) ? t + 1 : tnf) }
#undef G_TOKEN
            if (cn >= (unsigned)GA_NCH) break;
            c = cn;
        }
    }
}
__device__ __forceinline__ void phase_coef(const Args& a) {
    const int tid = tid_();
    const h16* PART = (const h16*)(a.ws + O_PART); const unsigned short* IDX = (const unsigned short*)(a.ws + O_IDX);
    const float* GATE = (const float*)(a.ws + O_GATE); const float* RS1 = (const float*)(a.ws + O_RS1);
    const float* USC = (const float*)(a.ws + O_USC); const float* VSC = (const float*)(a.ws + O_VSC);
    u32x4* CQ = (u32x4*)(a.ws + O_COEF); float* CS = (float*)(a.ws + O_COEFS);
    for (int task = blockIdx.x * NTHREADS + tid; task < MTOK * 8; task += gridDim.x * NTHREADS) {
        const size_t i = (size_t)task * 16;
        float sacc[16];
#pragma unroll
        for (int k = 0; k < 16; ++k) sacc[k] = 0.f;
#pragma unroll
        for (int j = 0; j < 8; ++j) { const h16x8 p0 = *(const h16x8*)(PART + (size_t)j * MTOK * 128 + i), p1 = *(const h16x8*)(PART + (size_t)j * MTOK * 128 + i + 8);
#pragma unroll
            for (int k = 0; k < 8; ++k) { sacc[k] += (float)p0[k]; sacc[8 + k] += (float)p1[k]; } }
        const u32x4 e0 = *(const u32x4*)(IDX + i), e1 = *(const u32x4*)(IDX + i + 8);
        const float rs = RS1[task >> 3];
        float c[16]; float mx = 0.f;
#pragma unroll
        for (int k = 0; k < 16; ++k) { const unsigned w = (k < 8) ? e0[(k & 7) >> 1] : e1[(k & 7) >> 1]; const unsigned e = (k & 1) ? (w >> 16) : (w & 0xffffu);
            c[k] = GATE[i + k] * gelu_tanh(rs * USC[e] * sacc[k]) * VSC[e]; mx = fmaxf(mx, fabsf(c[k])); }
        const float qmax = GA_C16 ? 32639.0f : 127.0f;
        const float inv = (mx > 0.f) ? qmax / mx : 0.f;
        u32x4 hw, lw;
#pragma unroll
        for (int g = 0; g < 4; ++g) { unsigned h4 = 0u, l4 = 0u;
#pragma unroll
            for (int b = 0; b < 4; ++b) { const int q = __float2int_rn(c[4 * g + b] * inv), hi = GA_C16 ? ((q + 128) >> 8) : q, lo = GA_C16 ? (q - (hi << 8)) : 0;
                h4 |= (unsigned)(hi & 0xff) << (8 * b); l4 |= (unsigned)(lo & 0xff) << (8 * b); }
            hw[g] = h4; lw[g] = l4; }
        CQ[(size_t)task * 2] = hw; CQ[(size_t)task * 2 + 1] = lw;
        CS[task] = mx / qmax;
    }
}

__device__ __forceinline__ void phase_final(const Args& a) {
    const int tid = tid_(), lane = tid & 63, wave = tid >> 6;
    const int gw = blockIdx.x * NWAVES + wave, NGW = gridDim.x * NWAVES;
    const float* part = (const float*)(a.ws + O_PART3); const float* fg = a.in[28];
    f32x4 g4[4];
#pragma unroll
    for (int j = 0; j < 4; ++j) g4[j] = *((const f32x4*)fg + lane + 64 * j);
    const h16* h3b = (const h16*)(a.ws + O_XN);
    for (int rq = gw; rq < MTOK; rq += 4 * NGW) {
        float sv[4]; h16x4 hv[4][4];
#pragma unroll
        for (int q = 0; q < 4; ++q) { const int r = rq + q * NGW; if (r < MTOK) { sv[q] = (lane < 16) ? part[(size_t)r * 16 + lane] : 0.f;
            const h16x4* hr = (const h16x4*)(h3b + (size_t)r * 1024) + lane;
#pragma unroll
            for (int j = 0; j < 4; ++j) hv[q][j] = hr[64 * j]; } }
#pragma unroll
        for (int q = 0; q < 4; ++q) { const int r = rq + q * NGW; if (r < MTOK) {
            const float s = wave_sum(sv[q]);
            const float rs = rsqrtf(s * (1.f / 1024.f) + NORM_EPS);
            f32x4* xr = (f32x4*)(a.out + (size_t)r * 1024) + lane;
#pragma unroll
            for (int j = 0; j < 4; ++j) { const h16x4 h = hv[q][j]; xr[64 * j] = (f32x4){(float)h[0], (float)h[1], (float)h[2], (float)h[3]} * rs * g4[j]; } } }
    }
}

constexpr int NPHASE = 19;
__global__ void __launch_bounds__(NTHREADS, 2) mk(Args a) {
    LAS unsigned char* lds = (LAS unsigned char*)smem;
    unsigned char* ws = a.ws;
    if (a.ph_hi < 0) { cg::grid_group grid = cg::this_grid(); grid.sync(); }
    volatile LAS unsigned* bst = (volatile LAS unsigned*)(lds + 131072);
    if ((threadIdx.x & 63) == 0) ((volatile LAS unsigned char*)(lds + LDS_WAVE_TAB))[hw_slot_()] = (unsigned char)(threadIdx.x >> 6);
    if (threadIdx.x < 16) bst[threadIdx.x] = 0u;
    __syncthreads();
    const XcdBarrier xbar = xcd_barrier_post((unsigned*)(a.ws + O_BAR), bst);
#define SYNC() xcd_barrier(xbar)
#define IN(k) (a.ph_lo <= (k) && (k) < a.ph_hi)
#define SEAM(k) do { if (IN(k) && IN((k) + 1)) SYNC(); } while (0)
#define REPS(k) ((((REP_MASK) >> (k)) & 1u) ? 2 : 1)
    const int G = gridDim.x, bid = blockIdx.x;
    if (IN(0)) for (int rep = 0; rep < REPS(0); ++rep) { if (rep) SYNC(); phase_prep(a, lds); } SEAM(0);
    if (IN(1)) for (int rep = 0; rep < REPS(1); ++rep) { if (rep) SYNC(); pg8::Gemm g{(const h16*)(ws + O_XN), (const h16*)(ws + O_WIN), MTOK, NIN, 1024, nullptr, nullptr}; pg8::StaticOrder S; S.init(MTOK, NIN, G, bid);
        EpiZ E{(h16*)(ws + O_ZC), (h16*)(ws + O_ZR), (h16*)(ws + O_ZG)}; pg8::gemm_phase(lds, g, S, E); } SEAM(1);
    if (IN(2)) for (int rep = 0; rep < REPS(2); ++rep) { if (rep) SYNC(); phase_conv(a); phase_rwkv_prep(a); } SEAM(2);
    if (IN(3)) for (int rep = 0; rep < REPS(3); ++rep) { if (rep) SYNC(); pg8::Gemm g{(const h16*)(ws + O_APR), (const h16*)(ws + O_WLR), MTOK, 1536, 256, nullptr, nullptr}; pg8::StaticOrder S; S.init(MTOK, 1536, G, bid);
        h16* R = (h16*)a.out; h16* KS = R + (size_t)MTOK * 512; h16* KK = KS + (size_t)2 * MTOK * 512;
        EpiLR E{a.in[7], a.in[9], a.in[13], (h16*)(ws + O_WD), KS, (h16*)(ws + O_BD), (h16*)(ws + O_GG), KK}; pg8::gemm_phase(lds, g, S, E); } SEAM(3);
    if (IN(4)) { for (int st = 0; st <= UT_SEG; ++st) { if (st) SYNC(); phase_ut_step(a, lds, st); } }
    SEAM(6);
    if (IN(7)) for (int rep = 0; rep < REPS(7); ++rep) { if (rep) SYNC(); phase_rwkv_post(a); } SEAM(7);
    if (IN(9)) for (int rep = 0; rep < REPS(9); ++rep) { if (rep) SYNC(); pg8::Gemm g{(const h16*)(ws + O_CA), (const h16*)(ws + O_WA), MTOK, 1024, 512, (const h16*)(ws + O_YB), (const h16*)(ws + O_WB)}; pg8::StaticOrder S; S.init(MTOK, 1024, G, bid);
        EpiMerged E{(const h16*)(ws + O_ZG), (h16*)(ws + O_MERGED)}; pg8::gemm_phase(lds, g, S, E); }
    SEAM(9);
    if (IN(10)) for (int rep = 0; rep < REPS(10); ++rep) { if (rep) SYNC(); pg8::Gemm g{(const h16*)(ws + O_MERGED), (const h16*)(ws + O_WO), MTOK, 1024, 1024, nullptr, nullptr}; pg8::StaticOrder S; S.init(MTOK, 1024, G, bid);
        EpiH1 E{a.in[0], (h16*)(ws + O_H1B), (float*)(ws + O_PART1)}; pg8::gemm_phase(lds, g, S, E); } SEAM(10);
    if (IN(11)) for (int rep = 0; rep < REPS(11); ++rep) { if (rep) SYNC(); pg8::Gemm g{(const h16*)(ws + O_H1B), (const h16*)(ws + O_WS), MTOK, 2048, 1024, nullptr, nullptr}; pg8::StaticOrder S; S.init(MTOK, 2048, G, bid);
        EpiF16 E{(h16*)(ws + O_SCORES), 2048}; pg8::gemm_phase(lds, g, S, E); } SEAM(11);
    if (IN(12)) for (int rep = 0; rep < REPS(12); ++rep) { if (rep) SYNC(); phase_topk(a, lds); } SEAM(12);
    if (IN(13)) for (int rep = 0; rep < REPS(13); ++rep) { if (rep) SYNC(); phase_gather<0>(a, 2 * rep); } SEAM(13);
    if (IN(14)) for (int rep = 0; rep < REPS(14); ++rep) { if (rep) SYNC(); phase_coef(a); }
    if (IN(14)) for (int rep = 0; rep < REPS(16); ++rep) { if (rep) SYNC(); pg8::Gemm g{(const h16*)(ws + O_P16), (const h16*)(ws + O_WP), MTOK, 1024, 256, nullptr, nullptr}; pg8::StaticOrder S; S.init(MTOK, 1024, G, bid);
        EpiF16 E{(h16*)(ws + O_PP), 1024}; pg8::gemm_phase(lds, g, S, E); } SEAM(14);
    if (IN(15)) for (int rep = 0; rep < REPS(15); ++rep) { if (rep) SYNC(); phase_gather<1>(a, 1 + 2 * rep); } SEAM(15);
    if (IN(17)) for (int rep = 0; rep < REPS(17); ++rep) { if (rep) SYNC(); pg8::Gemm g{(const h16*)(ws + O_H2B), (const h16*)(ws + O_WG), MTOK, 1024, 1024, nullptr, nullptr}; pg8::StaticOrder S; S.init(MTOK, 1024, G, bid);
        EpiGate E{(h16*)(ws + O_XN), (const h16*)(ws + O_H2B), (const h16*)(ws + O_PP), (const float*)(ws + O_SS2), (float*)(ws + O_PART3)}; pg8::gemm_phase(lds, g, S, E); } SEAM(17);
    if (IN(18)) for (int rep = 0; rep < REPS(18); ++rep) { if (rep) SYNC(); phase_final(a); }
}

extern "C" void kernel_launch(void* const* d_in, const int* in_sizes, int n_in, void* d_out, int out_size, void* d_ws, size_t ws_size, hipStream_t stream) {
    static int ready = 0, grid = NBLK;
    if (!ready) {
        if (n_in != 29 || ws_size < WS_END) { fprintf(stderr, "kernel_launch: unexpected n_in %d / ws %zu (need %zu)\n", n_in, ws_size, (size_t)WS_END); ready = -1; return; }
        if (hipFuncSetAttribute((const void*)mk, hipFuncAttributeMaxDynamicSharedMemorySize, LDS_BYTES) != hipSuccess) { fprintf(stderr, "hipFuncSetAttribute failed\n"); ready = -1; return; }
        int dev = 0, cus = 0, per_cu = 0;
        if (hipGetDevice(&dev) == hipSuccess && hipDeviceGetAttribute(&cus, hipDeviceAttributeMultiprocessorCount, dev) == hipSuccess &&
            hipOccupancyMaxActiveBlocksPerMultiprocessor(&per_cu, (const void*)mk, NTHREADS, LDS_BYTES) == hipSuccess && cus > 0 && per_cu > 0) grid = cus < NBLK ? cus : NBLK;
        else { (void)hipGetLastError(); grid = NBLK; }
        ready = 1;
    }
    if (ready < 0) return;
    Args a{};
    for (int i = 0; i < 29; ++i) a.in[i] = (const float*)d_in[i];
    a.out = (float*)d_out; a.ws = (unsigned char*)d_ws;
    (void)hipMemsetAsync((unsigned char*)d_ws + O_BAR, 0, 16384, stream);
    a.ph_lo = 0; a.ph_hi = NPHASE;
    void* args[] = {&a};
    if (hipLaunchCooperativeKernel((const void*)mk, dim3(grid), dim3(NTHREADS), args, LDS_BYTES, stream) != hipSuccess) fprintf(stderr, "cooperative launch failed (grid %d)\n", grid);
}
```

Baseline: 3.968 ms.

## Fuse PLE projection GEMM into gate GEMM and overlap RWKV post with scan

```diff
diff --git a/kernel.hip b/kernel.hip
--- a/kernel.hip
+++ b/kernel.hip
@@ -31,7 +31,7 @@
 constexpr size_t O_WO = O_WB + 1 * MiB;
 constexpr size_t O_WG = O_WO + 2 * MiB;
 constexpr size_t O_WP = O_WG + 2 * MiB;
-constexpr size_t O_WLR = O_WP + MiB / 2;
+constexpr size_t O_WLR = O_WP + 2 * MiB;
 constexpr size_t O_WS = O_WLR + 3 * MiB / 4;
 constexpr size_t O_U16 = O_WS + 4 * MiB;
 constexpr size_t O_V16 = O_U16 + 32 * MiB;
@@ -70,6 +70,7 @@
 constexpr size_t O_GATE = O_ZR + 16 * MiB;
 constexpr size_t O_PP = O_ZR + 64 * MiB;
 constexpr size_t O_SCORES = O_ZG;
+constexpr size_t O_P16P = O_ZG;
 
 struct Args {
     const float* in[29];
@@ -80,7 +81,7 @@
 
 constexpr int LDS_WAVE_TAB = 131072 + 64;
 extern __shared__ __attribute__((aligned(16))) unsigned char smem[];
-__device__ __forceinline__ int lane_() { return (int)__builtin_amdgcn_mbcnt_hi(~0u, __builtin_amdgcn_mbcnt_lo(~0u, 0u)); }
+__device__ __forceinline__ int lane_() { int l; asm volatile("v_mbcnt_lo_u32_b32 %0, -1, 0\n\tv_mbcnt_hi_u32_b32 %0, -1, %0" : "=v"(l)); return l; }
 __device__ __forceinline__ unsigned hw_slot_() { return (unsigned)__builtin_amdgcn_s_getreg((5 << 11) | 4) & 63u; }
 __device__ __forceinline__ int tid_() {
     const int w = (int)((volatile LAS unsigned char*)((LAS unsigned char*)smem + LDS_WAVE_TAB))[hw_slot_()];
@@ -193,7 +194,7 @@
 __device__ __forceinline__ int perm32(int rho) { const int n = rho >> 4, i = rho & 15; return 8 * (i >> 2) + 4 * n + (i & 3); }
 
 struct Unit { int pm, pn; };
-struct Gemm { const h16* A; const h16* Bt; int M, N, K; const h16* A2; const h16* Bt2; };
+struct Gemm { const h16* A; const h16* Bt; int M, N, K; const h16* A2; const h16* Bt2; int ld, K2; };
 
 struct StaticOrder {
     int nM, nN, nwg, G, c;
@@ -201,15 +202,15 @@
     __device__ bool next(int i, Unit& u) const {
         const long L = (long)i * G + c; if (L >= nwg) return false;
         int wgid = (int)L; { const int q = nwg / NXCD, r = nwg % NXCD, xcd = wgid % NXCD, off = wgid / NXCD; wgid = (xcd < r ? xcd * (q + 1) : r * (q + 1) + (xcd - r) * q) + off; }
-        const int nig = WGM * nN, gid = wgid / nig, fm = gid * WGM, gsz = (nM - fm) < WGM ? (nM - fm) : WGM;
-        u.pm = fm + ((wgid % nig) % gsz); u.pn = (wgid % nig) / gsz; return true;
+        const int nig = WGM * nN, gid = wgid / nig, fm = gid * WGM, rem = wgid - gid * nig;
+        u.pm = fm + (rem % WGM); u.pn = rem / WGM; return true;
     }
 };
 
 template <class Epi>
 __device__ __forceinline__ void gemm_phase(LAS unsigned char* lds, const Gemm g, const StaticOrder& S, const Epi& E) {
     const int tid = tid_(), wid = __builtin_amdgcn_readfirstlane(tid >> 6), lane = tid & 63, wr = wid >> 2, wc = wid & 3, fr = lane & 15, fq = lane >> 4;
-    const int K = g.K, nt = K / BK;
+    const int K = g.ld ? g.ld : g.K, nt0 = g.K / BK, nt1 = (g.K2 ? g.K2 : g.K) / BK;
     unsigned voffA[2], voffB[2];
 #pragma unroll
     for (int i = 0; i < 2; ++i) { int R, C; stage_rc(tid * 16 + i * 8192, R, C); const int Rb = (R & ~31) + perm32(R & 31);
@@ -254,6 +255,7 @@
         const bool has_next = TP ? (((ui + 1) & 1) ? (nxt = cur, true) : S.next((ui + 1) >> 1, nxt)) : S.next(ui + 1, nxt);
         const h16* gA_n = (TP && ((ui + 1) & 1)) ? g.A2 : g.A; const h16* gB_n = (TP && ((ui + 1) & 1)) ? g.Bt2 : g.Bt;
         const char* nA = has_next ? (const char*)gA_n + (size_t)nxt.pm * tstep : cA; const char* nB = has_next ? (const char*)gB_n + (size_t)nxt.pn * tstep : cB;
+        const int nt = (TP && (ui & 1)) ? nt1 : nt0;
         for (int t = 0; t < nt; t += 2) {
             const bool last = (t == nt - 2);
             const char* a1 = cA + (size_t)(t + 1) * kstep;
@@ -271,7 +273,8 @@
         if (wr == 0) PG8_BAR;
         if constexpr (TP) { if ((ui & 1) == 0) E.mid(acc, cur, wr, wc, fr, fq); else E(acc, cur, wr, wc, fr, fq); } else E(acc, cur, wr, wc, fr, fq);
         if (!has_next) break;
-        if (!(TP && (ui & 1) == 0))
+        bool keep = false; if constexpr (TP) keep = Epi::KEEP_ACC && ((ui & 1) == 0);
+        if (!keep)
 #pragma unroll
         for (int a = 0; a < 2; ++a)
 #pragma unroll
@@ -329,7 +332,7 @@
     }
 };
 struct EpiMerged {
-    static constexpr bool TWO_PART = true;
+    static constexpr bool TWO_PART = true, KEEP_ACC = true;
     const h16* zg; h16* merged;
     __device__ __forceinline__ void mid(f32x4 (&acc)[2][2][4][2], const Unit& u, int wr, int wc, int fr, int fq) const {
 #pragma unroll
@@ -434,6 +437,57 @@
                 { const int ln_ = fr + 16 * fq; ss += x16_(ss, ln_); ss += x32_(ss, ln_); }
                 if (fq == 0) part[(size_t)row * 16 + u.pn * 4 + wc] = ss;
             }
+        }
+    }
+};
+struct EpiPPGate {
+    static constexpr bool TWO_PART = true, KEEP_ACC = false;
+    h16* h3b; const h16* h2b; h16* pp; const float* rs2; float* part;
+    __device__ __forceinline__ void mid(f32x4 (&acc)[2][2][4][2], const Unit& u, int wr, int wc, int fr, int fq) const {
+#pragma unroll
+        for (int ai = 0; ai < 2; ++ai)
+#pragma unroll
+            for (int m = 0; m < 4; ++m) { const int row = u.pm * 256 + ai * 128 + wr * 64 + m * 16 + fr;
+#pragma unroll
+                for (int bj = 0; bj < 2; ++bj) { const int col = u.pn * 256 + bj * 128 + wc * 32 + 8 * fq;
+                    *(h16x8*)(pp + (size_t)row * 1024 + col) = pack8(acc[ai][bj][m][0], acc[ai][bj][m][1]); } }
+    }
+    __device__ __forceinline__ void operator()(AccRef acc, const Unit& u, int wr, int wc, int fr, int fq) const {
+#pragma unroll
+        for (int ai = 0; ai < 2; ++ai) {
+            float rsv[4]; h16x8 hvv[4][2], pvv[4][2];
+            { f32x4 sav[4], sbv[4];
+#pragma unroll
+              for (int m = 0; m < 4; ++m) { const int row = u.pm * 256 + ai * 128 + wr * 64 + m * 16 + fr; sav[m] = *(const f32x4*)(rs2 + (size_t)row * 8); sbv[m] = *(const f32x4*)(rs2 + (size_t)row * 8 + 4); }
+#pragma unroll
+              for (int m = 0; m < 4; ++m) { const f32x4 sa = sav[m], sb = sbv[m]; rsv[m] = rsqrtf(((sa[0] + sa[1]) + (sa[2] + sa[3]) + (sb[0] + sb[1]) + (sb[2] + sb[3])) * (1.f / 1024.f) + NORM_EPS); } }
+#pragma unroll
+          for (int m2 = 0; m2 < 4; m2 += 2) {
+#pragma unroll
+            for (int m = m2; m < m2 + 2; ++m) { const int row = u.pm * 256 + ai * 128 + wr * 64 + m * 16 + fr;
+#pragma unroll
+                for (int bj = 0; bj < 2; ++bj) { const int col = u.pn * 256 + bj * 128 + wc * 32 + 8 * fq;
+                    hvv[m][bj] = *(const h16x8*)(h2b + (size_t)row * 1024 + col); pvv[m][bj] = *(const h16x8*)(pp + (size_t)row * 1024 + col); } }
+#pragma unroll
+            for (int m = m2; m < m2 + 2; ++m) {
+                const int row = u.pm * 256 + ai * 128 + wr * 64 + m * 16 + fr; float ss = 0.f;
+                const float rs = rsv[m];
+#pragma unroll
+                for (int bj = 0; bj < 2; ++bj) {
+                    const int col = u.pn * 256 + bj * 128 + wc * 32 + 8 * fq;
+                    const h16x8 hv = hvv[m][bj];
+                    f32x4 o0 = (f32x4){(float)hv[0], (float)hv[1], (float)hv[2], (float)hv[3]}, o1 = (f32x4){(float)hv[4], (float)hv[5], (float)hv[6], (float)hv[7]};
+                    const h16x8 pv = pvv[m][bj];
+                    const f32x4 v0 = acc[ai][bj][m][0], v1 = acc[ai][bj][m][1];
+#pragma unroll
+                    for (int j = 0; j < 4; ++j) { o0[j] += sigmoidf_(rs * v0[j]) * (float)pv[j]; o1[j] += sigmoidf_(rs * v1[j]) * (float)pv[4 + j]; }
+                    *(h16x8*)(h3b + (size_t)row * 1024 + col) = pack8(o0, o1);
+                    ss += (o0[0] * o0[0] + o0[1] * o0[1]) + (o0[2] * o0[2] + o0[3] * o0[3]) + (o1[0] * o1[0] + o1[1] * o1[1]) + (o1[2] * o1[2] + o1[3] * o1[3]);
+                }
+                { const int ln_ = fr + 16 * fq; ss += x16_(ss, ln_); ss += x32_(ss, ln_); }
+                if (fq == 0) part[(size_t)row * 16 + u.pn * 4 + wc] = ss;
+            }
+          }
         }
     }
 };
@@ -465,7 +519,7 @@
             {a.in[18], nullptr, (h16*)(ws + O_WB), 512, 1024, 512, 0},
             {a.in[19], nullptr, (h16*)(ws + O_WO), 1024, 1024, 1024, 0},
             {a.in[26], a.in[25], (h16*)(ws + O_WG), 1024, 1024, 1024, 0},
-            {a.in[27], nullptr, (h16*)(ws + O_WP), 256, 1024, 256, 0},
+            {a.in[27], nullptr, (h16*)(ws + O_WP), 256, 1024, 1024, 0},
             {a.in[8], nullptr, (h16*)(ws + O_WLR), 64, 512, 256, 0},
             {a.in[10], nullptr, (h16*)(ws + O_WLR) + (size_t)512 * 256, 64, 512, 256, 64},
             {a.in[11], nullptr, (h16*)(ws + O_WLR) + (size_t)1024 * 256, 128, 512, 256, 128},
@@ -537,15 +591,6 @@
             if (lane == 0) ((float*)(ws + (tb ? O_VSC : O_USC)))[e] = mx * (1.0f / 127.0f);
         }
         if (blockIdx.x == 0 && tid < 32) ((unsigned*)(ws + O_CTR))[tid * 64] = 0u;
-        const f32x4* pp = (const f32x4*)a.in[1]; h16x4* dp = (h16x4*)(ws + O_P16);
-        const int np4 = MTOK * 256 / 4;
-        { const int st = gridDim.x * NTHREADS;
-          for (int i = blockIdx.x * NTHREADS + tid; i < np4; i += 4 * st) {
-            f32x4 pv[4];
-#pragma unroll
-            for (int q = 0; q < 4; ++q) if (i + q * st < np4) pv[q] = pp[i + q * st];
-#pragma unroll
-            for (int q = 0; q < 4; ++q) if (i + q * st < np4) dp[i + q * st] = pack4(pv[q]); } }
     }
     {
         const float* x = a.in[0]; h16* xn = (h16*)(ws + O_XN);
@@ -919,27 +964,30 @@
         for (int kt = 0; kt < 4; ++kt) sst[kt] = S[kt];
     }
 }
+constexpr int POST_EARLY = 2;
+__device__ __forceinline__ void phase_rwkv_post(const Args& a, int s0, int s1, int gw, int NGW);
 __device__ __forceinline__ void phase_ut_step(const Args& a, LAS unsigned char* lds, int st) {
     const int wave = tid_() >> 6;
     if (st >= 1 && wave <= 1) { phase_ut_seq(a, lds, st - 1); return; }
     if (st < UT_SEG) { if (st == 0) phase_ut_pre(a, lds, st, blockIdx.x * NWAVES + wave, gridDim.x * NWAVES); else phase_ut_pre(a, lds, st, blockIdx.x * 6 + (wave - 2), gridDim.x * 6); }
-}
-
-__device__ __forceinline__ void phase_rwkv_post(const Args& a) {
-    const int tid = tid_(), lane = tid & 63, wave = tid >> 6;
-    const int gw = blockIdx.x * NWAVES + wave, NGW = gridDim.x * NWAVES;
+    else phase_rwkv_post(a, 0, POST_EARLY, blockIdx.x * 6 + (wave - 2), gridDim.x * 6);
+}
+
+__device__ __forceinline__ void phase_rwkv_post(const Args& a, int s0, int s1, int gw, int NGW) {
+    const int lane = tid_() & 63;
+    const int per = (s1 - s0) * (SEQ / UT_SEG), NT = (MTOK / SEQ) * per;
     const h16* V = (const h16*)a.out + (size_t)2 * MTOK * 512;
     const h16* GG = (const h16*)(a.ws + O_GG); const h16* Y = (const h16*)(a.ws + O_Y); h16* YB = (h16*)(a.ws + O_YB); const float* BON = (const float*)(a.ws + O_BON);
     float lg[8], lb[8];
 #pragma unroll
     for (int j = 0; j < 8; ++j) { const int c = lane * 8 + j; lg[j] = a.in[15][c]; lb[j] = a.in[16][c]; }
-    for (int tq = gw; tq < MTOK; tq += 4 * NGW) {
-        h16x8 y8v[4], v8v[4], g8v[4]; float bsv[4];
-#pragma unroll
-        for (int q = 0; q < 4; ++q) { const int t = tq + q * NGW; if (t < MTOK) { const size_t o = (size_t)t * 512 + lane * 8;
+    for (int tq = gw; tq < NT; tq += 4 * NGW) {
+        h16x8 y8v[4], v8v[4], g8v[4]; float bsv[4]; int tv[4];
+#pragma unroll
+        for (int q = 0; q < 4; ++q) { const int n = tq + q * NGW; if (n < NT) { const int bq = n / per, t = bq * SEQ + s0 * (SEQ / UT_SEG) + (n - bq * per); tv[q] = t; const size_t o = (size_t)t * 512 + lane * 8;
             y8v[q] = *(const h16x8*)(Y + o); v8v[q] = *(const h16x8*)(V + o); g8v[q] = *(const h16x8*)(GG + o); bsv[q] = BON[(size_t)t * 8 + (lane >> 3)]; } }
 #pragma unroll
-        for (int q = 0; q < 4; ++q) { const int t = tq + q * NGW; if (t < MTOK) { const size_t o = (size_t)t * 512 + lane * 8;
+        for (int q = 0; q < 4; ++q) { const int n = tq + q * NGW; if (n < NT) { const int t = tv[q]; const size_t o = (size_t)t * 512 + lane * 8;
             const h16x8 y8 = y8v[q], v8 = v8v[q], g8 = g8v[q]; const float bs = bsv[q];
             float y[8]; float sm = 0.f;
 #pragma unroll
@@ -986,7 +1034,7 @@
     const int tid = tid_();
     const h16* SC = (const h16*)(a.ws + O_SCORES);
     const float* part = (const float*)(a.ws + O_PART1);
-    unsigned short* IDX = (unsigned short*)(a.ws + O_IDX); float* GATE = (float*)(a.ws + O_GATE); float* RS1 = (float*)(a.ws + O_RS1);
+    unsigned short* IDX = (unsigned short*)(a.ws + O_IDX); h16* GATE = (h16*)(a.ws + O_GATE); float* RS1 = (float*)(a.ws + O_RS1);
     LAS unsigned char* LI = lds;
     for (int task = blockIdx.x * NTHREADS + tid; task < MTOK * 8; task += gridDim.x * NTHREADS) {
         const int t = task >> 3, h = task & 7;
@@ -1057,9 +1105,9 @@
         i0[0] = id[0] | (id[1] << 16); i0[1] = id[2] | (id[3] << 16); i0[2] = id[4] | (id[5] << 16); i0[3] = id[6] | (id[7] << 16);
         i1[0] = id[8] | (id[9] << 16); i1[1] = id[10] | (id[11] << 16); i1[2] = id[12] | (id[13] << 16); i1[3] = id[14] | (id[15] << 16);
         u32x4* ip = (u32x4*)(IDX + (size_t)task * 16); ip[0] = i0; ip[1] = i1;
-        f32x4* gp = (f32x4*)(GATE + (size_t)task * 16);
-#pragma unroll
-        for (int k4 = 0; k4 < 4; ++k4) gp[k4] = (f32x4){e[4 * k4] * inv, e[4 * k4 + 1] * inv, e[4 * k4 + 2] * inv, e[4 * k4 + 3] * inv};
+        h16x8* gp = (h16x8*)(GATE + (size_t)task * 16);
+#pragma unroll
+        for (int k8 = 0; k8 < 2; ++k8) gp[k8] = pack8((f32x4){e[8 * k8] * inv, e[8 * k8 + 1] * inv, e[8 * k8 + 2] * inv, e[8 * k8 + 3] * inv}, (f32x4){e[8 * k8 + 4] * inv, e[8 * k8 + 5] * inv, e[8 * k8 + 6] * inv, e[8 * k8 + 7] * inv});
     }
 }
 
@@ -1098,7 +1146,7 @@
 template <int PH> __device__ __forceinline__ GSide g_ldside(__amdgpu_buffer_rsrc_t SD, __amdgpu_buffer_rsrc_t HR, int t, int j, int m, int r8) {
     GSide r;
     if (PH == 0) { r.a = __builtin_amdgcn_raw_buffer_load_b128(SD, 32 * m, t * 2048 + 256 * j, 0); r.b = __builtin_amdgcn_raw_buffer_load_b128(SD, 32 * m + 16, t * 2048 + 256 * j, 0); r.c = r.a; r.d = r.b; }
-    else { r.a = __builtin_amdgcn_raw_buffer_load_b128(SD, 32 * r8, t * 256, 0); r.b = __builtin_amdgcn_raw_buffer_load_b128(SD, 32 * r8 + 16, t * 256, 0);
+    else { r.a = __builtin_amdgcn_raw_buffer_load_b128(SD, 32 * r8, t * 256, 0); r.b = GA_C16 ? __builtin_amdgcn_raw_buffer_load_b128(SD, 32 * r8 + 16, t * 256, 0) : (u32x4){0u, 0u, 0u, 0u};
            r.c = (u32x4){__builtin_amdgcn_raw_buffer_load_b32(SD, 4 * r8, (int)(O_COEFS - O_COEF) + t * 32, 0), 0u, 0u, 0u}; r.d = r.c;
            r.d[0] = __builtin_amdgcn_raw_buffer_load_b32(HR, (128 * j + 16 * m + 2 * r8) * 2, t * 2048, 0); }
     return r;
@@ -1198,10 +1246,22 @@
         }
     }
 }
+__device__ __forceinline__ void phase_p16(const Args& a) {
+    const int tid = tid_();
+    const f32x4* pp = (const f32x4*)a.in[1]; h16* dp = (h16*)(a.ws + O_P16P);
+    const int np4 = MTOK * 64, st = gridDim.x * NTHREADS;
+    for (int i = blockIdx.x * NTHREADS + tid; i < np4; i += 4 * st) {
+        f32x4 pv[4];
+#pragma unroll
+        for (int q = 0; q < 4; ++q) if (i + q * st < np4) pv[q] = pp[i + q * st];
+#pragma unroll
+        for (int q = 0; q < 4; ++q) if (i + q * st < np4) { const int n = i + q * st; *(h16x4*)(dp + (size_t)(n >> 6) * 1024 + (n & 63) * 4) = pack4(pv[q]); }
+    }
+}
 __device__ __forceinline__ void phase_coef(const Args& a) {
     const int tid = tid_();
     const h16* PART = (const h16*)(a.ws + O_PART); const unsigned short* IDX = (const unsigned short*)(a.ws + O_IDX);
-    const float* GATE = (const float*)(a.ws + O_GATE); const float* RS1 = (const float*)(a.ws + O_RS1);
+    const h16* GATE = (const h16*)(a.ws + O_GATE); const float* RS1 = (const float*)(a.ws + O_RS1);
     const float* USC = (const float*)(a.ws + O_USC); const float* VSC = (const float*)(a.ws + O_VSC);
     u32x4* CQ = (u32x4*)(a.ws + O_COEF); float* CS = (float*)(a.ws + O_COEFS);
     for (int task = blockIdx.x * NTHREADS + tid; task < MTOK * 8; task += gridDim.x * NTHREADS) {
@@ -1214,11 +1274,12 @@
 #pragma unroll
             for (int k = 0; k < 8; ++k) { sacc[k] += (float)p0[k]; sacc[8 + k] += (float)p1[k]; } }
         const u32x4 e0 = *(const u32x4*)(IDX + i), e1 = *(const u32x4*)(IDX + i + 8);
+        const h16x8 gt0 = *(const h16x8*)(GATE + i), gt1 = *(const h16x8*)(GATE + i + 8);
         const float rs = RS1[task >> 3];
         float c[16]; float mx = 0.f;
 #pragma unroll
         for (int k = 0; k < 16; ++k) { const unsigned w = (k < 8) ? e0[(k & 7) >> 1] : e1[(k & 7) >> 1]; const unsigned e = (k & 1) ? (w >> 16) : (w & 0xffffu);
-            c[k] = GATE[i + k] * gelu_tanh(rs * USC[e] * sacc[k]) * VSC[e]; mx = fmaxf(mx, fabsf(c[k])); }
+            c[k] = (float)(k < 8 ? gt0[k & 7] : gt1[k & 7]) * gelu_tanh(rs * USC[e] * sacc[k]) * VSC[e]; mx = fmaxf(mx, fabsf(c[k])); }
         const float qmax = GA_C16 ? 32639.0f : 127.0f;
         const float inv = (mx > 0.f) ? qmax / mx : 0.f;
         u32x4 hw, lw;
@@ -1228,7 +1289,7 @@
             for (int b = 0; b < 4; ++b) { const int q = __float2int_rn(c[4 * g + b] * inv), hi = GA_C16 ? ((q + 128) >> 8) : q, lo = GA_C16 ? (q - (hi << 8)) : 0;
                 h4 |= (unsigned)(hi & 0xff) << (8 * b); l4 |= (unsigned)(lo & 0xff) << (8 * b); }
             hw[g] = h4; lw[g] = l4; }
-        CQ[(size_t)task * 2] = hw; CQ[(size_t)task * 2 + 1] = lw;
+        CQ[(size_t)task * 2] = hw; if (GA_C16) CQ[(size_t)task * 2 + 1] = lw;
         CS[task] = mx / qmax;
     }
 }
@@ -1282,7 +1343,7 @@
         EpiLR E{a.in[7], a.in[9], a.in[13], (h16*)(ws + O_WD), KS, (h16*)(ws + O_BD), (h16*)(ws + O_GG), KK}; pg8::gemm_phase(lds, g, S, E); } SEAM(3);
     if (IN(4)) { for (int st = 0; st <= UT_SEG; ++st) { if (st) SYNC(); phase_ut_step(a, lds, st); } }
     SEAM(6);
-    if (IN(7)) for (int rep = 0; rep < REPS(7); ++rep) { if (rep) SYNC(); phase_rwkv_post(a); } SEAM(7);
+    if (IN(7)) for (int rep = 0; rep < REPS(7); ++rep) { if (rep) SYNC(); phase_rwkv_post(a, POST_EARLY, UT_SEG, bid * NWAVES + (tid_() >> 6), G * NWAVES); } SEAM(7);
     if (IN(9)) for (int rep = 0; rep < REPS(9); ++rep) { if (rep) SYNC(); pg8::Gemm g{(const h16*)(ws + O_CA), (const h16*)(ws + O_WA), MTOK, 1024, 512, (const h16*)(ws + O_YB), (const h16*)(ws + O_WB)}; pg8::StaticOrder S; S.init(MTOK, 1024, G, bid);
         EpiMerged E{(const h16*)(ws + O_ZG), (h16*)(ws + O_MERGED)}; pg8::gemm_phase(lds, g, S, E); }
     SEAM(9);
@@ -1293,11 +1354,11 @@
     if (IN(12)) for (int rep = 0; rep < REPS(12); ++rep) { if (rep) SYNC(); phase_topk(a, lds); } SEAM(12);
     if (IN(13)) for (int rep = 0; rep < REPS(13); ++rep) { if (rep) SYNC(); phase_gather<0>(a, 2 * rep); } SEAM(13);
     if (IN(14)) for (int rep = 0; rep < REPS(14); ++rep) { if (rep) SYNC(); phase_coef(a); }
-    if (IN(14)) for (int rep = 0; rep < REPS(16); ++rep) { if (rep) SYNC(); pg8::Gemm g{(const h16*)(ws + O_P16), (const h16*)(ws + O_WP), MTOK, 1024, 256, nullptr, nullptr}; pg8::StaticOrder S; S.init(MTOK, 1024, G, bid);
-        EpiF16 E{(h16*)(ws + O_PP), 1024}; pg8::gemm_phase(lds, g, S, E); } SEAM(14);
-    if (IN(15)) for (int rep = 0; rep < REPS(15); ++rep) { if (rep) SYNC(); phase_gather<1>(a, 1 + 2 * rep); } SEAM(15);
-    if (IN(17)) for (int rep = 0; rep < REPS(17); ++rep) { if (rep) SYNC(); pg8::Gemm g{(const h16*)(ws + O_H2B), (const h16*)(ws + O_WG), MTOK, 1024, 1024, nullptr, nullptr}; pg8::StaticOrder S; S.init(MTOK, 1024, G, bid);
-        EpiGate E{(h16*)(ws + O_XN), (const h16*)(ws + O_H2B), (const h16*)(ws + O_PP), (const float*)(ws + O_SS2), (float*)(ws + O_PART3)}; pg8::gemm_phase(lds, g, S, E); } SEAM(17);
+    SEAM(14);
+    if (IN(15)) for (int rep = 0; rep < REPS(15); ++rep) { if (rep) SYNC(); phase_p16(a); phase_gather<1>(a, 1 + 2 * rep); } SEAM(15);
+    if (IN(17)) for (int rep = 0; rep < REPS(17); ++rep) { if (rep) SYNC();
+        pg8::Gemm g{(const h16*)(ws + O_P16P), (const h16*)(ws + O_WP), MTOK, 1024, 256, (const h16*)(ws + O_H2B), (const h16*)(ws + O_WG), 1024, 1024}; pg8::StaticOrder S; S.init(MTOK, 1024, G, bid);
+        EpiPPGate E{(h16*)(ws + O_XN), (const h16*)(ws + O_H2B), (h16*)(ws + O_PP), (const float*)(ws + O_SS2), (float*)(ws + O_PART3)}; pg8::gemm_phase(lds, g, S, E); } SEAM(17);
     if (IN(18)) for (int rep = 0; rep < REPS(18); ++rep) { if (rep) SYNC(); phase_final(a); }
 }
 
```

Result: no change. 3.943 ms (median of 3 runs) (-0.6%).
